# Kernel tuning notes

Measured on AMD Instinct MI355X. Metric: run time of the kernel, lower is better.

Reference implementation:

```python
"""One inference step of a hybrid chunk-causal streaming encoder (1 layer), two request groups, shared weights.

Layer: x -> RMSNorm -> ONE combined input projection whose columns are split among two parallel head groups:
  group A: multi-head latent attention (low-rank q and kv latents, decoupled rotary key), block-causal chunk mask
  group B: DSA-style sparse attention: lightweight ReLU indexer picks k = min(256, L/4) chunk-admissible keys per
           query, attention over the GATHERED keys (GQA) with a shared T5 relative-position bias
Each group output is multiplied by a SiLU gate of its width (Mamba-style widened branch), the two are concatenated
and sent through ONE output projection, plain residual add. Final RMSNorm.

Inputs:
  x_prompt (BATCH, SEQ, D_MODEL)          first SEQ frames of BATCH new streams, positions 0..SEQ-1
  x_sample (DEC_BATCH, DEC_SEQ, D_MODEL)  next frames of DEC_BATCH streams, positions PAST_LEN..PAST_LEN+DEC_SEQ-1
  cache_mla_ckv  (DEPTH, DEC_BATCH, PAST_LEN, A_KV_LORA)   normalised kv latent rows
  cache_mla_kpe  (DEPTH, DEC_BATCH, PAST_LEN, A_ROPE)      rotated decoupled key rows
  cache_dsa_k    (DEPTH, DEC_BATCH, PAST_LEN, B_KV_HEADS, B_HEAD_DIM)
  cache_dsa_v    (DEPTH, DEC_BATCH, PAST_LEN, B_KV_HEADS, B_HEAD_DIM)
  cache_dsa_kidx (DEPTH, DEC_BATCH, PAST_LEN, IDX_DIM)     indexer key rows
  weights (per-layer arrays have a leading DEPTH axis; rel_bias is shared by all layers)
Returns tuple:
  (y_prompt (BATCH, SEQ, D_MODEL), y_sample (DEC_BATCH, DEC_SEQ, D_MODEL),
   new_p_ckv (DEPTH, BATCH, SEQ, A_KV_LORA), new_p_kpe (DEPTH, BATCH, SEQ, A_ROPE),
   new_p_k (DEPTH, BATCH, SEQ, B_KV_HEADS, B_HEAD_DIM), new_p_v (same), new_p_kidx (DEPTH, BATCH, SEQ, IDX_DIM),
   new_s_ckv (DEPTH, DEC_BATCH, DEC_SEQ, A_KV_LORA), new_s_kpe (DEPTH, DEC_BATCH, DEC_SEQ, A_ROPE),
   new_s_k (DEPTH, DEC_BATCH, DEC_SEQ, B_KV_HEADS, B_HEAD_DIM), new_s_v (same),
   new_s_kidx (DEPTH, DEC_BATCH, DEC_SEQ, IDX_DIM))
"""
import math, functools
import jax, jax.numpy as jnp
from jax import lax
import numpy as np

D_MODEL = 1024
BATCH = 8
SEQ = 2048
DEPTH = 1
DEC_BATCH = 32
DEC_SEQ = 32
PAST_LEN = 4096

CHUNK = 64
Q_BLOCK = 128
EPS = 1e-6
A_HEADS = 8
A_NOPE = 64
A_ROPE = 32
A_V = 64
A_Q_LORA = 256
A_KV_LORA = 128
ROPE_THETA = 10000.0
A_WIDTH = A_HEADS * A_V
B_HEADS = 8
B_KV_HEADS = 2
B_HEAD_DIM = 64
B_WIDTH = B_HEADS * B_HEAD_DIM
IDX_HEADS = 8
IDX_DIM = 64
TOP_K_MAX = 256
N_BUCKETS = 32
MAX_DISTANCE = 128

D_MIX = A_WIDTH + B_WIDTH
SPLITS = (A_Q_LORA, A_KV_LORA, A_ROPE, A_WIDTH,
          B_WIDTH, B_KV_HEADS * B_HEAD_DIM, B_KV_HEADS * B_HEAD_DIM,
          IDX_HEADS * IDX_DIM, IDX_DIM, IDX_HEADS, B_WIDTH)
IN_WIDTH = (A_Q_LORA + A_KV_LORA + A_ROPE + A_WIDTH + B_WIDTH + 2 * B_KV_HEADS * B_HEAD_DIM
            + IDX_HEADS * IDX_DIM + IDX_DIM + IDX_HEADS + B_WIDTH)


def rmsnorm(x, g):
    xf = x.astype(jnp.float32)
    y = xf * lax.rsqrt(jnp.mean(xf * xf, axis=-1, keepdims=True) + EPS)
    return (y * g.astype(jnp.float32)).astype(x.dtype)


def rope(x, pos):
    half = A_ROPE // 2
    inv = ROPE_THETA ** (-jnp.arange(half, dtype=jnp.float32) / half)
    ang = pos.astype(jnp.float32)[:, None] * inv[None, :]
    bshape = (pos.shape[0],) + (1,) * (x.ndim - 3) + (half,)
    cos = jnp.cos(ang).reshape(bshape)
    sin = jnp.sin(ang).reshape(bshape)
    xf = x.astype(jnp.float32)
    x1, x2 = xf[..., :half], xf[..., half:]
    return jnp.concatenate([x1 * cos - x2 * sin, x1 * sin + x2 * cos], axis=-1).astype(x.dtype)


def t5_bucket(rel):
    nb = N_BUCKETS // 2
    max_exact = nb // 2
    ret = (rel > 0).astype(jnp.int32) * nb
    n = jnp.abs(rel)
    nf = jnp.maximum(n, 1).astype(jnp.float32)
    large = max_exact + (jnp.log(nf / max_exact) / math.log(MAX_DISTANCE / max_exact)
                         * (nb - max_exact)).astype(jnp.int32)
    large = jnp.minimum(large, nb - 1)
    return ret + jnp.where(n < max_exact, n, large)


def chunk_admissible(pos_q, pos_k):
    return (pos_q[:, None] // CHUNK) >= (pos_k[None, :] // CHUNK)


def project(x, pos, norm_g, w_in, q_norm_g, kv_norm_g, w_uq, w_uk):
    b, t = x.shape[0], x.shape[1]
    h = rmsnorm(x, norm_g)
    z = jnp.einsum('btd,de->bte', h, w_in)
    offs = [int(o) for o in np.cumsum(SPLITS)[:-1]]
    (c_q, c_kv, k_pe, gate_a, q_b, k_b, v_b, q_idx, k_idx, w_idx, gate_b) = jnp.split(z, offs, axis=-1)
    cq = rmsnorm(c_q, q_norm_g)
    q = jnp.einsum('btc,che->bthe', cq, w_uq)
    q_nope, q_pe = q[..., :A_NOPE], rope(q[..., A_NOPE:], pos)
    q_lat = jnp.einsum('bthn,chn->bthc', q_nope, w_uk)
    ckv = rmsnorm(c_kv, kv_norm_g)
    kpe = rope(k_pe, pos)
    q_b = q_b.reshape(b, t, B_HEADS, B_HEAD_DIM)
    k_b = k_b.reshape(b, t, B_KV_HEADS, B_HEAD_DIM)
    v_b = v_b.reshape(b, t, B_KV_HEADS, B_HEAD_DIM)
    q_idx = q_idx.reshape(b, t, IDX_HEADS, IDX_DIM)
    w_idx = w_idx * (IDX_HEADS ** -0.5)
    return q_lat, q_pe, ckv, kpe, gate_a, q_b, k_b, v_b, q_idx, k_idx, w_idx, gate_b


def mla_attend(ckv, kpe, pos_k, q_lat, q_pe, pos_q):
    s = (jnp.einsum('bthc,bsc->bhts', q_lat, ckv) + jnp.einsum('bthr,bsr->bhts', q_pe, kpe)).astype(jnp.float32)
    s = s * ((A_NOPE + A_ROPE) ** -0.5)
    s = jnp.where(chunk_admissible(pos_q, pos_k)[None, None], s, -jnp.inf)
    p = jax.nn.softmax(s, axis=-1).astype(ckv.dtype)
    return jnp.einsum('bhts,bsc->bthc', p, ckv)


def dsa_attend(k, v, k_idx, pos_k, rel_bias, n_top, q, q_idx, w_idx, pos_q):
    b, tq = q.shape[0], q.shape[1]
    dots = jnp.einsum('bthd,bsd->bths', q_idx, k_idx).astype(jnp.float32) * (IDX_DIM ** -0.5)
    score = jnp.einsum('bths,bth->bts', jax.nn.relu(dots), w_idx.astype(jnp.float32))
    score = jnp.where(chunk_admissible(pos_q, pos_k)[None], score, -jnp.inf)
    _, sel = lax.top_k(score, n_top)
    gather = jax.vmap(lambda rows, ib: rows[ib])
    k_sel = gather(k, sel)
    v_sel = gather(v, sel)
    pos_sel = pos_k[sel]
    valid = (pos_sel // CHUNK) <= (pos_q[None, :, None] // CHUNK)
    bias = rel_bias[t5_bucket(pos_sel - pos_q[None, :, None])].astype(jnp.float32)
    g = B_HEADS // B_KV_HEADS
    bias = jnp.moveaxis(bias.reshape(b, tq, n_top, B_KV_HEADS, g), 2, -1)
    qg = q.reshape(b, tq, B_KV_HEADS, g, B_HEAD_DIM)
    logits = jnp.einsum('btkgd,btjkd->btkgj', qg, k_sel).astype(jnp.float32) * (B_HEAD_DIM ** -0.5) + bias
    logits = jnp.where(valid[:, :, None, None, :], logits, -jnp.inf)
    p = jax.nn.softmax(logits, axis=-1).astype(v.dtype)
    o = jnp.einsum('btkgj,btjkd->btkgd', p, v_sel)
    return o.reshape(b, tq, B_HEADS, B_HEAD_DIM)


def sweep(fn, q_args, pos_q):
    b, t = q_args[0].shape[0], q_args[0].shape[1]
    nb = t // Q_BLOCK
    blk = lambda a: jnp.moveaxis(a.reshape((b, nb, Q_BLOCK) + a.shape[2:]), 1, 0)
    xs = tuple(blk(a) for a in q_args) + (pos_q.reshape(nb, Q_BLOCK),)
    out = lax.map(lambda args: fn(*args), xs)
    return jnp.moveaxis(out, 0, 1).reshape((b, t) + out.shape[3:])


def combine(x, o_lat, o_b, gate_a, gate_b, w_uv, w_out):
    b, t = x.shape[0], x.shape[1]
    o_a = jnp.einsum('bthc,chv->bthv', o_lat, w_uv).reshape(b, t, A_WIDTH)
    mix = jnp.concatenate([o_a * jax.nn.silu(gate_a), o_b.reshape(b, t, B_WIDTH) * jax.nn.silu(gate_b)], axis=-1)
    return x + jnp.einsum('bte,ed->btd', mix, w_out)


def setup_inputs(seed: int = 0) -> dict:
    key = jax.random.key(seed)
    ks = jax.random.split(key, 20)
    f = jnp.float32
    nrm = lambda k, shape, scale: jax.random.normal(k, shape, f) * scale
    return {
        "x_prompt": nrm(ks[0], (BATCH, SEQ, D_MODEL), 1.0),
        "x_sample": nrm(ks[1], (DEC_BATCH, DEC_SEQ, D_MODEL), 1.0),
        "cache_mla_ckv": nrm(ks[2], (DEPTH, DEC_BATCH, PAST_LEN, A_KV_LORA), 1.0),
        "cache_mla_kpe": nrm(ks[3], (DEPTH, DEC_BATCH, PAST_LEN, A_ROPE), 1.0),
        "cache_dsa_k": nrm(ks[4], (DEPTH, DEC_BATCH, PAST_LEN, B_KV_HEADS, B_HEAD_DIM), 1.0),
        "cache_dsa_v": nrm(ks[5], (DEPTH, DEC_BATCH, PAST_LEN, B_KV_HEADS, B_HEAD_DIM), 1.0),
        "cache_dsa_kidx": nrm(ks[6], (DEPTH, DEC_BATCH, PAST_LEN, IDX_DIM), 1.0),
        "norm_g": 1.0 + nrm(ks[7], (DEPTH, D_MODEL), 0.01),
        "w_in": nrm(ks[8], (DEPTH, D_MODEL, IN_WIDTH), D_MODEL ** -0.5),
        "mla_q_norm_g": 1.0 + nrm(ks[9], (DEPTH, A_Q_LORA), 0.01),
        "mla_kv_norm_g": 1.0 + nrm(ks[10], (DEPTH, A_KV_LORA), 0.01),
        "mla_w_uq": nrm(ks[11], (DEPTH, A_Q_LORA, A_HEADS, A_NOPE + A_ROPE), A_Q_LORA ** -0.5),
        "mla_w_uk": nrm(ks[12], (DEPTH, A_KV_LORA, A_HEADS, A_NOPE), A_KV_LORA ** -0.5),
        "mla_w_uv": nrm(ks[13], (DEPTH, A_KV_LORA, A_HEADS, A_V), A_KV_LORA ** -0.5),
        "rel_bias": nrm(ks[14], (N_BUCKETS, B_HEADS), 0.1),
        "w_out": nrm(ks[15], (DEPTH, D_MIX, D_MODEL), D_MIX ** -0.5),
        "final_norm_g": 1.0 + nrm(ks[16], (D_MODEL,), 0.01),
    }


def reference(x_prompt, x_sample, cache_mla_ckv, cache_mla_kpe, cache_dsa_k, cache_dsa_v, cache_dsa_kidx,
              norm_g, w_in, mla_q_norm_g, mla_kv_norm_g, mla_w_uq, mla_w_uk, mla_w_uv, rel_bias, w_out,
              final_norm_g):
    t_p = x_prompt.shape[1]
    t_s = x_sample.shape[1]
    past = cache_mla_ckv.shape[2]
    pos_p = jnp.arange(t_p, dtype=jnp.int32)
    pos_s = past + jnp.arange(t_s, dtype=jnp.int32)
    pos_all = jnp.arange(past + t_s, dtype=jnp.int32)
    n_top_p = min(TOP_K_MAX, t_p // 4)
    n_top_s = min(TOP_K_MAX, (past + t_s) // 4)

    xp, xs = x_prompt, x_sample
    p_ckv, p_kpe, p_k, p_v, p_kidx = [], [], [], [], []
    s_ckv, s_kpe, s_k, s_v, s_kidx = [], [], [], [], []
    for l in range(DEPTH):
        lw = (norm_g[l], w_in[l], mla_q_norm_g[l], mla_kv_norm_g[l], mla_w_uq[l], mla_w_uk[l])
        (q_lat, q_pe, ckv, kpe, gate_a, q_b, k_b, v_b, q_idx, k_idx, w_idx, gate_b) = project(xp, pos_p, *lw)
        o_lat = sweep(functools.partial(mla_attend, ckv, kpe, pos_p), (q_lat, q_pe), pos_p)
        o_b = sweep(functools.partial(dsa_attend, k_b, v_b, k_idx, pos_p, rel_bias, n_top_p),
                    (q_b, q_idx, w_idx), pos_p)
        xp = combine(xp, o_lat, o_b, gate_a, gate_b, mla_w_uv[l], w_out[l])
        p_ckv.append(ckv); p_kpe.append(kpe); p_k.append(k_b); p_v.append(v_b); p_kidx.append(k_idx)
        (q_lat, q_pe, ckv, kpe, gate_a, q_b, k_b, v_b, q_idx, k_idx, w_idx, gate_b) = project(xs, pos_s, *lw)
        ckv_all = jnp.concatenate([cache_mla_ckv[l], ckv], axis=1)
        kpe_all = jnp.concatenate([cache_mla_kpe[l], kpe], axis=1)
        k_all = jnp.concatenate([cache_dsa_k[l], k_b], axis=1)
        v_all = jnp.concatenate([cache_dsa_v[l], v_b], axis=1)
        kidx_all = jnp.concatenate([cache_dsa_kidx[l], k_idx], axis=1)
        o_lat = mla_attend(ckv_all, kpe_all, pos_all, q_lat, q_pe, pos_s)
        o_b = dsa_attend(k_all, v_all, kidx_all, pos_all, rel_bias, n_top_s, q_b, q_idx, w_idx, pos_s)
        xs = combine(xs, o_lat, o_b, gate_a, gate_b, mla_w_uv[l], w_out[l])
        s_ckv.append(ckv); s_kpe.append(kpe); s_k.append(k_b); s_v.append(v_b); s_kidx.append(k_idx)

    y_prompt = rmsnorm(xp, final_norm_g)
    y_sample = rmsnorm(xs, final_norm_g)
    return (y_prompt, y_sample,
            jnp.stack(p_ckv), jnp.stack(p_kpe), jnp.stack(p_k), jnp.stack(p_v), jnp.stack(p_kidx),
            jnp.stack(s_ckv), jnp.stack(s_kpe), jnp.stack(s_k), jnp.stack(s_v), jnp.stack(s_kidx))
```

## Files before the change

kernel.hip:

```cpp
#include <hip/hip_runtime.h>
#include <stdint.h>
#include <stdio.h>

typedef _Float16 h16;
typedef h16 h8 __attribute__((ext_vector_type(8)));
typedef h16 h4 __attribute__((ext_vector_type(4)));
typedef h16 h2 __attribute__((ext_vector_type(2)));
typedef float f16v __attribute__((ext_vector_type(16)));
typedef short s4v __attribute__((vector_size(8)));
typedef __attribute__((address_space(3))) s4v* lds_s4p;

#define DI __device__ __forceinline__
#define MFMA32(a, b, c) __builtin_amdgcn_mfma_f32_32x32x16_f16((a), (b), (c), 0, 0, 0)

#define NTOK 17408
#define NP 16384
#define DM 1024
#define INW 2792
#define INWP 2816
#define PAST 4096
#define SKEYS 4128
#define NBLK_THREADS 512

#define OFF_Y 0
#define OFF_P_CKV 17825792
#define OFF_P_KPE 19922944
#define OFF_P_K 20447232
#define OFF_P_V 22544384
#define OFF_P_KIDX 24641536
#define OFF_S_CKV 25690112
#define OFF_S_KPE 25821184
#define OFF_S_K 25853952
#define OFF_S_V 25985024
#define OFF_S_KIDX 26116096

#define ZC_CQ 0
#define ZC_CKV 256
#define ZC_KPE 384
#define ZC_GA 416
#define ZC_QB 928
#define ZC_KB 1440
#define ZC_VB 1568
#define ZC_QI 1696
#define ZC_KI 2208
#define ZC_WI 2272
#define ZC_GB 2280

#define LOG2E 1.4426950408889634f
#define QM_SCALE 0.14724444602590306f
#define QB_SCALE 0.18033688011112042f
#define WI_SCALE 0.04419417382415922f
#define NEGBIG (-1.0e30f)
#define RESC_T 8.0f

#define SMEM_BYTES 131072
#define SC_STRIDE_P 2048
#define SC_STRIDE_S 4160
#define MASK_W 132
#define N_ITEMS 1088

struct P {
  const float *x_p, *x_s, *c_ckv, *c_kpe, *c_k, *c_v, *c_kidx, *norm_g, *w_in, *qn_g, *kvn_g, *w_uq, *w_uk, *w_uv,
      *rel_bias, *w_out, *fn_g;
  float* out;
  h16 *hX, *CQ, *Wt_in, *Wt_out, *Wq, *Wuv, *QM, *KM, *GA, *GB, *QB, *KB, *VB, *QI, *KI, *mix, *XN;
  float *WI, *ropeC, *ropeS, *scP, *scS, *RQP;
  unsigned* counters;
};

DI int crow(int i, int hh) { return (i & 3) + 8 * (i >> 2) + 4 * hh; }
DI float wave_sum(float v) {
#pragma unroll
  for (int off = 32; off > 0; off >>= 1) v += __shfl_xor(v, off);
  return v;
}
DI float wave_max(float v) {
#pragma unroll
  for (int off = 32; off > 0; off >>= 1) v = fmaxf(v, __shfl_xor(v, off));
  return v;
}
DI float wave_min(float v) {
#pragma unroll
  for (int off = 32; off > 0; off >>= 1) v = fminf(v, __shfl_xor(v, off));
  return v;
}
DI h4 trread(const h16* p) {
  s4v r = __builtin_amdgcn_ds_read_tr16_b64_v4i16((lds_s4p)(p));
  return __builtin_bit_cast(h4, r);
}
DI h8 cat8(h4 a, h4 b) { return __builtin_shufflevector(a, b, 0, 1, 2, 3, 4, 5, 6, 7); }
typedef __attribute__((address_space(3))) h8* lds_h8p;
typedef __attribute__((address_space(3))) const char* lds_ccp;
DI unsigned lds_off(const void* p) { return (unsigned)(uintptr_t)(lds_ccp)p; }
DI h8 lds_ld8(unsigned a) { return *(lds_h8p)(uintptr_t)a; }
DI h4 lds_tr(unsigned a) { return __builtin_bit_cast(h4, __builtin_amdgcn_ds_read_tr16_b64_v4i16((lds_s4p)(uintptr_t)a)); }
DI unsigned opaque_u(unsigned x) { asm volatile("" : "+v"(x)); return x; }
DI h8 cvt8(float4 a, float4 b) {
  h8 r;
  r[0] = (h16)a.x; r[1] = (h16)a.y; r[2] = (h16)a.z; r[3] = (h16)a.w;
  r[4] = (h16)b.x; r[5] = (h16)b.y; r[6] = (h16)b.z; r[7] = (h16)b.w;
  return r;
}
DI h8 zero8() { h8 r; for (int i = 0; i < 8; ++i) r[i] = (h16)0.f; return r; }
DI float fast_exp2(float x) { return __builtin_amdgcn_exp2f(x); }
DI float silu(float x) { return x * __builtin_amdgcn_rcpf(1.f + __expf(-x)); }
DI int rope_idx(int t) { return t < NP ? (t & 2047) : 2048 + ((t - NP) & 31); }
DI int opaque_tid() { int t = threadIdx.x; asm volatile("" : "+v"(t)); return t; }
#define XB_CNT(x) (256 + 64 * (x))
#define XB_ARR(x) (256 + 64 * (16 + (x)))
#define XB_GEN(x) (256 + 64 * (32 + (x)))
#define XB_TOP (256 + 64 * 48)
#define XB_WORDS (256 + 64 * 49)
DI unsigned xb_ld(unsigned* q) { return __hip_atomic_load(q, __ATOMIC_RELAXED, __HIP_MEMORY_SCOPE_AGENT); }
struct XBar { unsigned* w; unsigned x, nloc, nx; };
DI void xcd_barrier(XBar& xb, unsigned k, char* smem) {
  asm volatile("s_waitcnt vmcnt(0)" ::: "memory");
  __syncthreads();
  volatile unsigned* bc = (volatile unsigned*)(smem + SMEM_BYTES - 64);
  if (threadIdx.x == 0) {
    if (k == 1u) {
      const unsigned G = gridDim.x;
      unsigned sum, nxx;
      do {
        sum = 0u; nxx = 0u;
        for (int j = 0; j < 16; ++j) { const unsigned c = xb_ld(&xb.w[XB_CNT(j)]); sum += c; nxx += (c != 0u); }
        if (sum != G) __builtin_amdgcn_s_sleep(2);
      } while (sum != G);
      bc[0] = xb_ld(&xb.w[XB_CNT(xb.x)]);
      bc[1] = nxx;
    }
  }
  if (k == 1u) {
    __syncthreads();
    xb.nloc = (unsigned)__builtin_amdgcn_readfirstlane((int)bc[0]);
    xb.nx = (unsigned)__builtin_amdgcn_readfirstlane((int)bc[1]);
  }
  if (threadIdx.x == 0) {
    const unsigned old = __hip_atomic_fetch_add(&xb.w[XB_ARR(xb.x)], 1u, __ATOMIC_RELAXED, __HIP_MEMORY_SCOPE_AGENT);
    if (old + 1u == k * xb.nloc) {
      __builtin_amdgcn_fence(__ATOMIC_RELEASE, "agent");
      asm volatile("s_waitcnt vmcnt(0)" ::: "memory");
      __hip_atomic_fetch_add(&xb.w[XB_TOP], 1u, __ATOMIC_RELAXED, __HIP_MEMORY_SCOPE_AGENT);
      while (xb_ld(&xb.w[XB_TOP]) < k * xb.nx) __builtin_amdgcn_s_sleep(1);
      __hip_atomic_store(&xb.w[XB_GEN(xb.x)], k, __ATOMIC_RELAXED, __HIP_MEMORY_SCOPE_AGENT);
    } else {
      while (xb_ld(&xb.w[XB_GEN(xb.x)]) < k) __builtin_amdgcn_s_sleep(1);
    }
    __builtin_amdgcn_fence(__ATOMIC_ACQUIRE, "agent");
    asm volatile("s_waitcnt vmcnt(0)" ::: "memory");
  }
  __syncthreads();
}
DI void grid_barrier(unsigned* bar, unsigned target) {
  asm volatile("s_waitcnt vmcnt(0)" ::: "memory");
  __syncthreads();
  if (threadIdx.x == 0) {
    __builtin_amdgcn_fence(__ATOMIC_RELEASE, "agent");
    asm volatile("s_waitcnt vmcnt(0)" ::: "memory");
    __hip_atomic_fetch_add(bar, 1u, __ATOMIC_RELAXED, __HIP_MEMORY_SCOPE_AGENT);
    while (__hip_atomic_load(bar, __ATOMIC_RELAXED, __HIP_MEMORY_SCOPE_AGENT) < target) __builtin_amdgcn_s_sleep(2);
    __builtin_amdgcn_fence(__ATOMIC_ACQUIRE, "agent");
    asm volatile("s_waitcnt vmcnt(0)" ::: "memory");
  }
  __syncthreads();
}
typedef float f2v __attribute__((ext_vector_type(2)));
DI float max3f(float a, float b, float c) {
  float d;
  asm("v_max3_f32 %0, %1, %2, %3" : "=v"(d) : "v"(a), "v"(b), "v"(c));
  return d;
}
DI float xhalf_max(float x) {
  const auto r = __builtin_amdgcn_permlane32_swap(__float_as_uint(x), __float_as_uint(x), false, false);
  float d;
  asm("v_max_f32 %0, %1, %2" : "=v"(d) : "v"(__uint_as_float(r[0])), "v"(__uint_as_float(r[1])));
  return d;
}
DI void mfma_settle() {
  __builtin_amdgcn_sched_barrier(0);
  asm volatile("s_nop 7\n\ts_nop 7");
  __builtin_amdgcn_sched_barrier(0);
}
DI float relu1(float x) { float d; asm("v_max_f32 %0, 0, %1" : "=v"(d) : "v"(x)); return d; }
#define MASKINIT(dst, im, BIT, nbv) asm volatile("v_bfe_i32 %0, %1, " #BIT ", 1\n\tv_and_b32 %0, %0, %2" : "=&v"(dst) : "v"(im), "v"(nbv))
#define MASKINIT16(S, im, nbv)                                                                                  \
  { float _t;                                                                                                   \
    MASKINIT(_t, im, 0, nbv); S[0] = _t; MASKINIT(_t, im, 1, nbv); S[1] = _t; MASKINIT(_t, im, 2, nbv); S[2] = _t;     \
    MASKINIT(_t, im, 3, nbv); S[3] = _t; MASKINIT(_t, im, 8, nbv); S[4] = _t; MASKINIT(_t, im, 9, nbv); S[5] = _t;     \
    MASKINIT(_t, im, 10, nbv); S[6] = _t; MASKINIT(_t, im, 11, nbv); S[7] = _t; MASKINIT(_t, im, 16, nbv); S[8] = _t;  \
    MASKINIT(_t, im, 17, nbv); S[9] = _t; MASKINIT(_t, im, 18, nbv); S[10] = _t; MASKINIT(_t, im, 19, nbv); S[11] = _t; \
    MASKINIT(_t, im, 24, nbv); S[12] = _t; MASKINIT(_t, im, 25, nbv); S[13] = _t; MASKINIT(_t, im, 26, nbv); S[14] = _t; \
    MASKINIT(_t, im, 27, nbv); S[15] = _t; }
DI void pin8(const h8& v) { asm volatile("" ::"v"(v)); }
DI void pinf(const float& v) { asm volatile("" ::"v"(v)); }
DI void wavebar() { asm volatile("s_waitcnt lgkmcnt(0)" ::: "memory"); }

__constant__ float c_inv_freq[16] = {1.000000000e+00f, 5.623413324e-01f, 3.162277639e-01f, 1.778279394e-01f,
                                     1.000000015e-01f, 5.623413250e-02f, 3.162277490e-02f, 1.778279431e-02f,
                                     9.999999776e-03f, 5.623413250e-03f, 3.162277630e-03f, 1.778279431e-03f,
                                     1.000000047e-03f, 5.623413017e-04f, 3.162277571e-04f, 1.778279402e-04f};

DI void sincos_acc(float angf, float* so, float* co) {
  const double a = (double)angf;
  const double q = rint(a * 0.6366197723675814);
  double t = fma(-q, 1.5707963267948966, a);
  t = fma(-q, 6.123233995736766e-17, t);
  const int qi = ((int)q) & 3;
  const double t2 = t * t;
  double sn = -1.0 / 1307674368000.0;
  sn = fma(sn, t2, 1.0 / 6227020800.0);
  sn = fma(sn, t2, -1.0 / 39916800.0);
  sn = fma(sn, t2, 1.0 / 362880.0);
  sn = fma(sn, t2, -1.0 / 5040.0);
  sn = fma(sn, t2, 1.0 / 120.0);
  sn = fma(sn, t2, -1.0 / 6.0);
  sn = fma(sn * t2, t, t);
  double cs = 1.0 / 20922789888000.0;
  cs = fma(cs, t2, -1.0 / 87178291200.0);
  cs = fma(cs, t2, 1.0 / 479001600.0);
  cs = fma(cs, t2, -1.0 / 3628800.0);
  cs = fma(cs, t2, 1.0 / 40320.0);
  cs = fma(cs, t2, -1.0 / 720.0);
  cs = fma(cs, t2, 1.0 / 24.0);
  cs = fma(cs, t2, -0.5);
  cs = fma(cs, t2, 1.0);
  double s, c;
  if (qi == 0) { s = sn; c = cs; }
  else if (qi == 1) { s = cs; c = -sn; }
  else if (qi == 2) { s = -sn; c = -cs; }
  else { s = -cs; c = sn; }
  *so = (float)s; *co = (float)c;
}

DI void transpose_to_h(const float* __restrict__ src, int K, int N, int Npad, h16* __restrict__ dst, char* smem) {
  float* tile = (float*)smem;
  const int tid = opaque_tid();
  const int ktn = K / 64, ntn = Npad / 64;
  for (int tix = blockIdx.x; tix < ktn * ntn; tix += gridDim.x) {
    const int k0 = (tix / ntn) * 64, n0 = (tix % ntn) * 64;
    {
      const int nn = tid & 63;
#pragma unroll
      for (int i = 0; i < 8; ++i) {
        const int kk = (tid >> 6) + 8 * i;
        const int n = n0 + nn;
        tile[kk * 65 + nn] = (n < N) ? src[(size_t)(k0 + kk) * N + n] : 0.f;
      }
    }
    __syncthreads();
    {
      const int kk = tid & 63;
#pragma unroll
      for (int i = 0; i < 8; ++i) {
        const int nn = (tid >> 6) + 8 * i;
        dst[(size_t)(n0 + nn) * K + k0 + kk] = (h16)tile[kk * 65 + nn];
      }
    }
    __syncthreads();
  }
}

DI void phase0(const P& p, char* smem) {
  const int tid = opaque_tid(), lane = tid & 63, w = tid >> 6;
  const int gw = blockIdx.x * 8 + w, nw = gridDim.x * 8;
  const int gt = blockIdx.x * NBLK_THREADS + tid, nt = gridDim.x * NBLK_THREADS;
  for (int k0 = 0; gw + nw * k0 < NTOK; k0 += 5) {
    float4 v[5][4];
    float ss[5];
#pragma unroll
    for (int rr = 0; rr < 5; ++rr) {
      const int row = gw + nw * (k0 + rr);
      if (row < NTOK) {
        const float* x = row < NP ? p.x_p + (size_t)row * DM : p.x_s + (size_t)(row - NP) * DM;
#pragma unroll
        for (int i = 0; i < 4; ++i) v[rr][i] = ((const float4*)x)[lane + 64 * i];
      } else {
#pragma unroll
        for (int i = 0; i < 4; ++i) v[rr][i] = make_float4(0.f, 0.f, 0.f, 0.f);
      }
    }
#pragma unroll
    for (int rr = 0; rr < 5; ++rr) {
      float a = 0.f;
#pragma unroll
      for (int i = 0; i < 4; ++i)
        a += v[rr][i].x * v[rr][i].x + v[rr][i].y * v[rr][i].y + v[rr][i].z * v[rr][i].z + v[rr][i].w * v[rr][i].w;
      ss[rr] = a;
    }
#pragma unroll
    for (int off = 32; off > 0; off >>= 1) {
#pragma unroll
      for (int rr = 0; rr < 5; ++rr) ss[rr] += __shfl_xor(ss[rr], off);
    }
    float4 g[4];
#pragma unroll
    for (int i = 0; i < 4; ++i) g[i] = ((const float4*)p.norm_g)[lane + 64 * i];
#pragma unroll
    for (int rr = 0; rr < 5; ++rr) {
      const int row = gw + nw * (k0 + rr);
      if (row < NTOK) {
        const float rstd = rsqrtf(ss[rr] * (1.f / 1024.f) + 1e-6f);
#pragma unroll
        for (int i = 0; i < 4; ++i) {
          h4 o;
          o[0] = (h16)(v[rr][i].x * rstd * g[i].x); o[1] = (h16)(v[rr][i].y * rstd * g[i].y);
          o[2] = (h16)(v[rr][i].z * rstd * g[i].z); o[3] = (h16)(v[rr][i].w * rstd * g[i].w);
          *(h4*)(p.hX + (size_t)row * DM + (lane + 64 * i) * 4) = o;
        }
      }
    }
  }
  transpose_to_h(p.w_in, 1024, INW, INWP, p.Wt_in, smem);
  transpose_to_h(p.w_out, 1024, 1024, 1024, p.Wt_out, smem);
  for (int wt = gw; wt < 256; wt += nw) {
    const int hd = wt >> 5, k0 = ((wt >> 2) & 7) * 32, c0 = (wt & 3) * 32;
    const int r = lane & 31, hh = lane >> 5;
    f16v D;
#pragma unroll
    for (int i = 0; i < 16; ++i) D[i] = 0.f;
#pragma unroll
    for (int t = 0; t < 4; ++t) {
      const float* ap = p.w_uq + (size_t)(k0 + r) * 768 + hd * 96 + 16 * t + 8 * hh;
      const float* bp = p.w_uk + (size_t)(c0 + r) * 512 + hd * 64 + 16 * t + 8 * hh;
      const h8 a = cvt8(*(const float4*)ap, *(const float4*)(ap + 4));
      const h8 bq = cvt8(*(const float4*)bp, *(const float4*)(bp + 4));
      D = MFMA32(a, bq, D);
    }
#pragma unroll
    for (int g4 = 0; g4 < 4; ++g4) {
      const int k = k0 + 8 * g4 + 4 * hh;
      const float4 g = *(const float4*)(p.qn_g + k);
      h4 o;
      o[0] = (h16)(D[4 * g4 + 0] * g.x); o[1] = (h16)(D[4 * g4 + 1] * g.y);
      o[2] = (h16)(D[4 * g4 + 2] * g.z); o[3] = (h16)(D[4 * g4 + 3] * g.w);
      *(h4*)(p.Wq + (size_t)(hd * 128 + c0 + r) * 256 + k) = o;
    }
  }
  for (int idx = gt; idx < 256 * 256; idx += nt) {
    const int n = 1024 + (idx >> 8), k = idx & 255;
    const int hd = (n - 1024) >> 5, rr = (n - 1024) & 31;
    p.Wq[(size_t)n * 256 + k] = (h16)(p.w_uq[(size_t)k * 768 + hd * 96 + 64 + rr] * p.qn_g[k]);
  }
  for (int idx = gt; idx < 8 * 64 * 128; idx += nt) {
    const int j = idx & 7, ln = (idx >> 3) & 63, sq = (idx >> 9) & 1, dt = (idx >> 10) & 3, vt = (idx >> 12) & 1, hd = idx >> 13;
    const int v = 32 * vt + (ln & 31);
    const int c = 32 * dt + 16 * sq + 8 * (j >> 2) + 4 * (ln >> 5) + (j & 3);
    p.Wuv[idx] = (h16)p.w_uv[(size_t)c * 512 + hd * 64 + v];
  }
  for (int idx = gt; idx < 2080 * 16; idx += nt) {
    const int pi = idx >> 4, j = idx & 15;
    const int pos = pi < 2048 ? pi : PAST + (pi - 2048);
    const float ang = (float)pos * c_inv_freq[j];
    float s, c;
    sincos_acc(ang, &s, &c);
    p.ropeC[idx] = c; p.ropeS[idx] = s;
  }
}

template <int BM, int BN, int WGM, int WGN>
DI void gemm_tile(const h16* __restrict__ A, int lda, const h16* __restrict__ B, int ldb, int K, int m0, int n0,
                  char* smem) {
  constexpr int LS = 72, TS = 136;
  constexpr int TM = BM / WGM, TN = BN / WGN, MI = TM / 32, NI = TN / 32;
  constexpr int ACH = BM * 8 / NBLK_THREADS, BCH = BN * 8 / NBLK_THREADS;
  h16* sA = (h16*)smem;
  h16* sB = sA + 2 * BM * LS;
  const int tid = opaque_tid(), lane = tid & 63, w = tid >> 6;
  const int wm = w / WGN, wn = w % WGN;
  const int r = lane & 31, hh = lane >> 5;
  f16v acc[MI][NI];
#pragma unroll
  for (int mi = 0; mi < MI; ++mi)
#pragma unroll
    for (int ni = 0; ni < NI; ++ni)
#pragma unroll
      for (int i = 0; i < 16; ++i) acc[mi][ni][i] = 0.f;
  h8 ra[ACH], rb[BCH];
  const int KT = K / 64;
#define GLOAD(kt)                                                                                   \
  {                                                                                                 \
    _Pragma("unroll") for (int i = 0; i < ACH; ++i) {                                               \
      const int q = tid + NBLK_THREADS * i;                                                         \
      ra[i] = *(const h8*)(A + (size_t)(m0 + (q >> 3)) * lda + (kt) * 64 + (q & 7) * 8);            \
    }                                                                                               \
    _Pragma("unroll") for (int i = 0; i < BCH; ++i) {                                               \
      const int q = tid + NBLK_THREADS * i;                                                         \
      rb[i] = *(const h8*)(B + (size_t)(n0 + (q >> 3)) * ldb + (kt) * 64 + (q & 7) * 8);            \
    }                                                                                               \
  }
#define SSTORE(buf)                                                                                 \
  {                                                                                                 \
    _Pragma("unroll") for (int i = 0; i < ACH; ++i) {                                               \
      const int q = tid + NBLK_THREADS * i;                                                         \
      *(h8*)(sA + ((buf) * BM + (q >> 3)) * LS + (q & 7) * 8) = ra[i];                              \
    }                                                                                               \
    _Pragma("unroll") for (int i = 0; i < BCH; ++i) {                                               \
      const int q = tid + NBLK_THREADS * i;                                                         \
      *(h8*)(sB + ((buf) * BN + (q >> 3)) * LS + (q & 7) * 8) = rb[i];                              \
    }                                                                                               \
  }
  GLOAD(0);
  SSTORE(0);
  __syncthreads();
  int buf = 0;
  for (int kt = 0; kt < KT; ++kt) {
    if (kt + 1 < KT) GLOAD(kt + 1);
    const h16* a_base = sA + (buf * BM + wm * TM + r) * LS + 8 * hh;
    const h16* b_base = sB + (buf * BN + wn * TN + r) * LS + 8 * hh;
#pragma unroll
    for (int t = 0; t < 4; ++t) {
      h8 af[MI], bf[NI];
#pragma unroll
      for (int mi = 0; mi < MI; ++mi) af[mi] = *(const h8*)(a_base + mi * 32 * LS + t * 16);
#pragma unroll
      for (int ni = 0; ni < NI; ++ni) bf[ni] = *(const h8*)(b_base + ni * 32 * LS + t * 16);
#pragma unroll
      for (int mi = 0; mi < MI; ++mi)
#pragma unroll
        for (int ni = 0; ni < NI; ++ni) acc[mi][ni] = MFMA32(bf[ni], af[mi], acc[mi][ni]);
    }
    if (kt + 1 < KT) SSTORE(buf ^ 1);
    __syncthreads();
    buf ^= 1;
  }
#undef GLOAD
#undef SSTORE
  h16* T = (h16*)smem;
#pragma unroll
  for (int mi = 0; mi < MI; ++mi)
#pragma unroll
    for (int ni = 0; ni < NI; ++ni)
#pragma unroll
      for (int g4 = 0; g4 < 4; ++g4) {
        h4 o;
#pragma unroll
        for (int jj = 0; jj < 4; ++jj) o[jj] = (h16)acc[mi][ni][4 * g4 + jj];
        *(h4*)(T + (wm * TM + mi * 32 + r) * TS + wn * TN + ni * 32 + 8 * g4 + 4 * hh) = o;
      }
  __syncthreads();
}

template <int OP>
DI void epi_simple(const h16* T, int m0, h16* dst, int ld, int col0, int tid) {
  h8 v[8];
#pragma unroll
  for (int it = 0; it < 8; ++it) {
    const int q = tid + NBLK_THREADS * it;
    v[it] = *(const h8*)(T + (q >> 4) * 136 + (q & 15) * 8);
  }
#pragma unroll
  for (int it = 0; it < 8; ++it) {
    const int q = tid + NBLK_THREADS * it;
    h8 o;
#pragma unroll
    for (int e = 0; e < 8; ++e) {
      const float x = (float)v[it][e];
      o[e] = (OP == 1) ? (h16)silu(x) : (OP == 2) ? (h16)(x * QB_SCALE) : v[it][e];
    }
    *(h8*)(dst + (size_t)(m0 + (q >> 4)) * ld + col0 + (q & 15) * 8) = o;
  }
}
DI float4 f4_lo(h8 v) { return make_float4((float)v[0], (float)v[1], (float)v[2], (float)v[3]); }
DI float4 f4_hi(h8 v) { return make_float4((float)v[4], (float)v[5], (float)v[6], (float)v[7]); }
typedef float f32x4 __attribute__((ext_vector_type(4)));
typedef __attribute__((address_space(3))) unsigned* lds_u32p;
DI int g8_lds_byte(int r, int c) {
  const int st = (r >> 4) * 2 + (c >> 5), rr = r & 15, cc = c & 31, ob = rr * 64 + cc * 2;
  return st * 1024 + (ob ^ (((ob >> 9) & 1) << 5));
}
DI void g8_stage_rc(int b, int& R, int& C) {
  const int st = b / 1024, sb = b % 1024, swz = sb ^ (((sb >> 9) & 1) << 5);
  R = (st >> 1) * 16 + swz / 64;
  C = (st & 1) * 32 + (swz % 64) / 2;
}
#define G8_HT (128 * 64)
DI void gemm8_mainloop(const h16* __restrict__ A, const h16* __restrict__ Bt, int K, int brow, int bcol, char* smem,
                       f32x4 (&acc)[2][2][4][2]) {
  h16* shm = (h16*)smem;
  const int tid = opaque_tid();
  const int wid = tid >> 6, lane = tid & 63, wr = wid >> 2, wc = wid & 3, fr = lane & 15, fq = lane >> 4;
  int so[2];
#pragma unroll
  for (int i = 0; i < 2; ++i) { int R, C; g8_stage_rc(tid * 16 + i * 8192, R, C); so[i] = R * K + C; }
#define G8_SA(b, h) (shm + ((b) * 2 + (h)) * G8_HT)
#define G8_SB(b, h) (shm + (4 + (b) * 2 + (h)) * G8_HT)
#define G8_STAGE(Pp, BASE, br, kt)                                                                        \
  do {                                                                                                    \
    const h16* _bp = (BASE) + (size_t)(br) * K + (kt) * 64;                              \
    _Pragma("unroll") for (int _i = 0; _i < 2; ++_i) {                                                    \
      const h16* _g = _bp + so[_i];                                                                       \
      __builtin_amdgcn_global_load_lds((const unsigned*)_g,                                               \
                                       (lds_u32p)((char*)(Pp) + tid * 16 + _i * 8192), 16, 0, 0);         \
    }                                                                                                     \
  } while (0)
#define G8_LDA(dst, b, h)                                                                                 \
  _Pragma("unroll") for (int m = 0; m < 4; ++m) _Pragma("unroll") for (int k = 0; k < 2; ++k)             \
    dst[m][k] = *(const h8*)((const char*)G8_SA(b, h) + g8_lds_byte(wr * 64 + m * 16 + fr, k * 32 + fq * 8))
#define G8_LDB(dst, b, h)                                                                                 \
  _Pragma("unroll") for (int n = 0; n < 2; ++n) _Pragma("unroll") for (int k = 0; k < 2; ++k)             \
    dst[n][k] = *(const h8*)((const char*)G8_SB(b, h) + g8_lds_byte(wc * 32 + n * 16 + fr, k * 32 + fq * 8))
#define G8_MMA(ai, bj, At, Bq)                                                                            \
  do {                                                                                                    \
    __builtin_amdgcn_s_setprio(1);                                                                        \
    _Pragma("unroll") for (int m = 0; m < 4; ++m) _Pragma("unroll") for (int n = 0; n < 2; ++n)           \
      _Pragma("unroll") for (int k = 0; k < 2; ++k)                                                       \
        acc[ai][bj][m][n] = __builtin_amdgcn_mfma_f32_16x16x32_f16(Bq[n][k], At[m][k], acc[ai][bj][m][n], 0, 0, 0); \
    __builtin_amdgcn_s_setprio(0);                                                                        \
  } while (0)
#define G8_WAIT_V(n) asm volatile("s_waitcnt vmcnt(" #n ")" ::: "memory")
#define G8_WAIT_L(n) asm volatile("s_waitcnt lgkmcnt(" #n ")" ::: "memory")
#define G8_BAR __builtin_amdgcn_s_barrier()
#define G8_SCHED __builtin_amdgcn_sched_barrier(0)
#pragma unroll
  for (int a = 0; a < 2; ++a)
#pragma unroll
    for (int b = 0; b < 2; ++b)
#pragma unroll
      for (int m = 0; m < 4; ++m)
#pragma unroll
        for (int n = 0; n < 2; ++n) acc[a][b][m][n] = f32x4{0.f, 0.f, 0.f, 0.f};
  h8 At[4][2], B0[2][2], B1[2][2];
  const int nt = K / 64;
  G8_STAGE(G8_SB(0, 0), Bt, bcol, 0); G8_STAGE(G8_SA(0, 0), A, brow, 0);
  G8_STAGE(G8_SB(0, 1), Bt, bcol + 128, 0); G8_STAGE(G8_SA(0, 1), A, brow + 128, 0);
  if (wr == 1) G8_BAR;
  G8_WAIT_V(4); G8_BAR;
  G8_STAGE(G8_SB(1, 0), Bt, bcol, 1); G8_STAGE(G8_SA(1, 0), A, brow, 1); G8_STAGE(G8_SB(1, 1), Bt, bcol + 128, 1);
  G8_WAIT_V(6); G8_BAR;
  for (int t = 0; t < nt - 2; t += 2) {
    G8_LDB(B0, 0, 0); G8_SCHED; G8_LDA(At, 0, 0); G8_STAGE(G8_SA(1, 1), A, brow + 128, t + 1);
    G8_WAIT_L(8); G8_BAR; G8_WAIT_L(0); G8_MMA(0, 0, At, B0); G8_BAR; G8_SCHED;
    G8_LDB(B1, 0, 1); G8_STAGE(G8_SB(0, 0), Bt, bcol, t + 2);
    G8_BAR; G8_WAIT_L(0); G8_MMA(0, 1, At, B1); G8_BAR;
    G8_LDA(At, 0, 1); G8_STAGE(G8_SA(0, 0), A, brow, t + 2);
    G8_BAR; G8_WAIT_L(0); G8_MMA(1, 0, At, B0); G8_BAR; G8_SCHED;
    G8_STAGE(G8_SB(0, 1), Bt, bcol + 128, t + 2);
    G8_WAIT_V(6); G8_BAR; G8_MMA(1, 1, At, B1); G8_BAR;
    G8_LDB(B0, 1, 0); G8_SCHED; G8_LDA(At, 1, 0); G8_STAGE(G8_SA(0, 1), A, brow + 128, t + 2);
    G8_WAIT_L(8); G8_BAR; G8_WAIT_L(0); G8_MMA(0, 0, At, B0); G8_BAR; G8_SCHED;
    G8_LDB(B1, 1, 1); G8_STAGE(G8_SB(1, 0), Bt, bcol, t + 3);
    G8_BAR; G8_WAIT_L(0); G8_MMA(0, 1, At, B1); G8_BAR;
    G8_LDA(At, 1, 1); G8_STAGE(G8_SA(1, 0), A, brow, t + 3);
    G8_BAR; G8_WAIT_L(0); G8_MMA(1, 0, At, B0); G8_BAR; G8_SCHED;
    G8_STAGE(G8_SB(1, 1), Bt, bcol + 128, t + 3);
    G8_WAIT_V(6); G8_BAR; G8_MMA(1, 1, At, B1); G8_BAR;
  }
  { G8_LDB(B0, 0, 0); G8_LDA(At, 0, 0); G8_STAGE(G8_SA(1, 1), A, brow + 128, nt - 1);
    G8_BAR; G8_WAIT_L(0); G8_MMA(0, 0, At, B0); G8_BAR;
    G8_LDB(B1, 0, 1); G8_BAR; G8_WAIT_L(0); G8_MMA(0, 1, At, B1); G8_BAR;
    G8_LDA(At, 0, 1); G8_WAIT_V(4); G8_BAR; G8_WAIT_L(0); G8_MMA(1, 0, At, B0); G8_MMA(1, 1, At, B1); G8_BAR; }
  { G8_LDB(B0, 1, 0); G8_LDA(At, 1, 0); G8_WAIT_V(2); G8_BAR; G8_WAIT_L(0); G8_MMA(0, 0, At, B0); G8_BAR;
    G8_LDB(B1, 1, 1); G8_WAIT_V(0); G8_BAR; G8_WAIT_L(0); G8_MMA(0, 1, At, B1); G8_BAR;
    G8_LDA(At, 1, 1); G8_BAR; G8_WAIT_L(0); G8_MMA(1, 0, At, B0); G8_MMA(1, 1, At, B1); G8_BAR; }
  if (wr == 0) G8_BAR;
#undef G8_SA
#undef G8_SB
#undef G8_STAGE
#undef G8_LDA
#undef G8_LDB
#undef G8_MMA
}

DI void p1_epilogue(const P& p, const h16* T, int m0, int n0, int nt, bool isP) {
  constexpr int TS = 136;
  const int tid = opaque_tid(), lane = tid & 63, w = tid >> 6;
  if (nt == 2) {
    for (int rr = w; rr < 256; rr += 8) {
      const int m = m0 + rr;
      const h2 v2 = *(const h2*)(T + rr * TS + 2 * lane);
      const float a = (float)v2[0], b = (float)v2[1];
      const float ss = wave_sum(a * a + b * b);
      const float rstd = rsqrtf(ss * (1.f / 128.f) + 1e-6f);
      const float2 g = *(const float2*)(p.kvn_g + 2 * lane);
      const float o0 = a * rstd * g.x, o1 = b * rstd * g.y;
      float* oc = isP ? p.out + OFF_P_CKV + (size_t)m * 128 : p.out + OFF_S_CKV + (size_t)(m - NP) * 128;
      *(float2*)(oc + 2 * lane) = make_float2(o0, o1);
      h2 o; o[0] = (h16)o0; o[1] = (h16)o1;
      *(h2*)(p.KM + (size_t)m * 160 + 2 * lane) = o;
    }
  } else if (nt >= 4 && nt <= 6) {
    epi_simple<1>(T, m0, p.GA, 512, n0 - ZC_GA, tid);
  } else if (nt >= 8 && nt <= 10) {
    epi_simple<2>(T, m0, p.QB, 512, n0 - ZC_QB, tid);
  } else if (nt >= 14 && nt <= 16) {
    epi_simple<0>(T, m0, p.QI, 512, n0 - ZC_QI, tid);
  } else if (nt >= 18 && nt <= 20) {
    epi_simple<1>(T, m0, p.GB, 512, n0 - ZC_GB, tid);
  } else {
#pragma unroll 1
    for (int it = 0; it < 8; ++it) {
      const int q = tid + NBLK_THREADS * it;
      const int row = q >> 4, ch = q & 15;
      const int col = n0 + ch * 8, m = m0 + row;
      const int ms = isP ? m : m - NP;
      const h8 v = *(const h8*)(T + row * TS + ch * 8);
      if (col < ZC_CKV) {
        *(h8*)(p.CQ + (size_t)m * 256 + col) = v;
        float ss = 0.f;
#pragma unroll
        for (int e = 0; e < 8; ++e) ss += (float)v[e] * (float)v[e];
        ss += __shfl_xor(ss, 1); ss += __shfl_xor(ss, 2); ss += __shfl_xor(ss, 4); ss += __shfl_xor(ss, 8);
        if (ch == 0) p.RQP[(size_t)m * 2 + nt] = ss;
      } else if (col < ZC_GA) {
        const int j0 = col - ZC_KPE;
        const bool hiHalf = j0 >= 16;
        const h8 u = *(const h8*)(T + row * TS + (hiHalf ? ch - 2 : ch + 2) * 8);
        const int ri = rope_idx(m) * 16 + (j0 & 15);
        const float4 c0 = *(const float4*)(p.ropeC + ri), c1 = *(const float4*)(p.ropeC + ri + 4);
        const float4 s0 = *(const float4*)(p.ropeS + ri), s1 = *(const float4*)(p.ropeS + ri + 4);
        const float cs[8] = {c0.x, c0.y, c0.z, c0.w, c1.x, c1.y, c1.z, c1.w};
        const float sn[8] = {s0.x, s0.y, s0.z, s0.w, s1.x, s1.y, s1.z, s1.w};
        float o[8];
        h8 oh;
#pragma unroll
        for (int e = 0; e < 8; ++e) {
          const float mine = (float)v[e], other = (float)u[e];
          o[e] = hiHalf ? (other * sn[e] + mine * cs[e]) : (mine * cs[e] - other * sn[e]);
          oh[e] = (h16)o[e];
        }
        float* oc = (isP ? p.out + OFF_P_KPE : p.out + OFF_S_KPE) + (size_t)ms * 32 + j0;
        *(float4*)oc = make_float4(o[0], o[1], o[2], o[3]);
        *(float4*)(oc + 4) = make_float4(o[4], o[5], o[6], o[7]);
        *(h8*)(p.KM + (size_t)m * 160 + 128 + j0) = oh;
      } else if (col < ZC_QB) {
        h8 o;
#pragma unroll
        for (int e = 0; e < 8; ++e) o[e] = (h16)silu((float)v[e]);
        *(h8*)(p.GA + (size_t)m * 512 + (col - ZC_GA)) = o;
      } else if (col < ZC_KB) {
        h8 o;
#pragma unroll
        for (int e = 0; e < 8; ++e) o[e] = (h16)((float)v[e] * QB_SCALE);
        *(h8*)(p.QB + (size_t)m * 512 + (col - ZC_QB)) = o;
      } else if (col < ZC_QI) {
        const bool isK = col < ZC_VB;
        const int c0 = col - (isK ? ZC_KB : ZC_VB);
        float* oc = (isK ? (isP ? p.out + OFF_P_K : p.out + OFF_S_K) : (isP ? p.out + OFF_P_V : p.out + OFF_S_V)) +
                    (size_t)ms * 128 + c0;
        *(float4*)oc = f4_lo(v);
        *(float4*)(oc + 4) = f4_hi(v);
        *(h8*)((isK ? p.KB : p.VB) + (size_t)m * 128 + c0) = v;
      } else if (col < ZC_KI) {
        *(h8*)(p.QI + (size_t)m * 512 + (col - ZC_QI)) = v;
      } else if (col < ZC_WI) {
        float* oc = (isP ? p.out + OFF_P_KIDX : p.out + OFF_S_KIDX) + (size_t)ms * 64 + (col - ZC_KI);
        *(float4*)oc = f4_lo(v);
        *(float4*)(oc + 4) = f4_hi(v);
        *(h8*)(p.KI + (size_t)m * 64 + (col - ZC_KI)) = v;
      } else if (col < ZC_GB) {
        float* oc = p.WI + (size_t)m * 8;
        const float4 a = f4_lo(v), b = f4_hi(v);
        *(float4*)oc = make_float4(a.x * WI_SCALE, a.y * WI_SCALE, a.z * WI_SCALE, a.w * WI_SCALE);
        *(float4*)(oc + 4) = make_float4(b.x * WI_SCALE, b.y * WI_SCALE, b.z * WI_SCALE, b.w * WI_SCALE);
      } else if (col < INW) {
        h8 o;
#pragma unroll
        for (int e = 0; e < 8; ++e) o[e] = (h16)silu((float)v[e]);
        *(h8*)(p.GB + (size_t)m * 512 + (col - ZC_GB)) = o;
      }
    }
  }
}

DI void phase1(const P& p, char* smem) {
  constexpr int TS = 136;
  h16* T = (h16*)smem;
  const int ntiles = 68 * 11;
  const int xcd = blockIdx.x & 7, lb = blockIdx.x >> 3, nlb = gridDim.x >> 3;
  const int per = (ntiles + 7) >> 3;
  const int tend = (xcd * per + per) < ntiles ? (xcd * per + per) : ntiles;
  for (int L = xcd * per + lb; L < tend; L += nlb) {
    const int pg = L / 44, rem = L - pg * 44;
    const int pn = rem >> 2, mt = pg * 4 + (rem & 3);
    const int m0 = mt * 256;
    const bool isP = mt < 64;
    f32x4 acc[2][2][4][2];
    gemm8_mainloop(p.hX, p.Wt_in, DM, m0, pn * 256, smem, acc);
    __syncthreads();
    const int tid = opaque_tid();
    const int wid = tid >> 6, lane = tid & 63, wr = wid >> 2, wc = wid & 3, fr = lane & 15, fq = lane >> 4;
#pragma unroll
    for (int bj = 0; bj < 2; ++bj) {
#pragma unroll
      for (int ai = 0; ai < 2; ++ai)
#pragma unroll
        for (int m = 0; m < 4; ++m)
#pragma unroll
          for (int n = 0; n < 2; ++n)
          {
            h4 o;
#pragma unroll
            for (int jj = 0; jj < 4; ++jj) o[jj] = (h16)acc[ai][bj][m][n][jj];
            *(h4*)(T + (ai * 128 + wr * 64 + m * 16 + fr) * TS + wc * 32 + n * 16 + fq * 4) = o;
          }
      __syncthreads();
      p1_epilogue(p, T, m0, pn * 256 + bj * 128, pn * 2 + bj, isP);
      __syncthreads();
    }
  }
}

DI size_t qm_index(int m, int hd, int d) {
  return ((((size_t)(m >> 5) * 8 + hd) * 10 + (d >> 4)) * 64 + (((d >> 3) & 1) * 32 + (m & 31))) * 8 + (d & 7);
}
DI void phase1b(const P& p, char* smem) {
  constexpr int TS = 136;
  h16* T = (h16*)smem;
  float* rq = (float*)(smem + 128 * 1024 - 2048);
  const int ntiles = 68 * 5;
  for (int tile = blockIdx.x; tile < ntiles; tile += gridDim.x) {
    const int mt = tile / 5, pn = tile % 5;
    const int m0 = mt * 256;
    f32x4 acc[2][2][4][2];
    gemm8_mainloop(p.CQ, p.Wq, 256, m0, pn * 256, smem, acc);
    __syncthreads();
    const int tid = opaque_tid();
    if (tid < 256) {
      const float2 pp = *(const float2*)(p.RQP + (size_t)(m0 + tid) * 2);
      rq[tid] = rsqrtf((pp.x + pp.y) * (1.f / 256.f) + 1e-6f) * QM_SCALE;
    }
    const int wid = tid >> 6, lane = tid & 63, wr = wid >> 2, wc = wid & 3, fr = lane & 15, fq = lane >> 4;
#pragma unroll
    for (int bj = 0; bj < 2; ++bj) {
      const int nt = pn * 2 + bj;
#pragma unroll
      for (int ai = 0; ai < 2; ++ai)
#pragma unroll
        for (int m = 0; m < 4; ++m)
#pragma unroll
          for (int n = 0; n < 2; ++n)
          {
            h4 o;
#pragma unroll
            for (int jj = 0; jj < 4; ++jj) o[jj] = (h16)acc[ai][bj][m][n][jj];
            *(h4*)(T + (ai * 128 + wr * 64 + m * 16 + fr) * TS + wc * 32 + n * 16 + fq * 4) = o;
          }
      __syncthreads();
#pragma unroll 2
      for (int it = 0; it < 8; ++it) {
        const int q = tid + NBLK_THREADS * it;
        const int row = q >> 4, ch = q & 15;
        const int m = m0 + row;
        const float sc = rq[row];
        const h8 v = *(const h8*)(T + row * TS + ch * 8);
        h8 o;
        int hd, d0;
        if (nt < 8) {
          hd = nt; d0 = ch * 8;
#pragma unroll
          for (int e = 0; e < 8; ++e) o[e] = (h16)((float)v[e] * sc);
        } else {
          hd = (nt - 8) * 4 + (ch >> 2);
          const int j0 = (ch & 3) * 8;
          d0 = 128 + j0;
          const bool hiHalf = j0 >= 16;
          const h8 u = *(const h8*)(T + row * TS + (hiHalf ? ch - 2 : ch + 2) * 8);
          const int ri = rope_idx(m) * 16 + (j0 & 15);
          const float4 c0 = *(const float4*)(p.ropeC + ri), c1 = *(const float4*)(p.ropeC + ri + 4);
          const float4 s0 = *(const float4*)(p.ropeS + ri), s1 = *(const float4*)(p.ropeS + ri + 4);
          const float cs[8] = {c0.x, c0.y, c0.z, c0.w, c1.x, c1.y, c1.z, c1.w};
          const float sn[8] = {s0.x, s0.y, s0.z, s0.w, s1.x, s1.y, s1.z, s1.w};
#pragma unroll
          for (int e = 0; e < 8; ++e) {
            const float mine = (float)v[e] * sc, other = (float)u[e] * sc;
            o[e] = (h16)(hiHalf ? (other * sn[e] + mine * cs[e]) : (mine * cs[e] - other * sn[e]));
          }
        }
        *(h8*)(p.QM + qm_index(m, hd, d0)) = o;
      }
      __syncthreads();
    }
  }
}

template <bool SAMPLE>
DI void mla_item(const P& p, int b, int tok0, int nkeys, char* smem, const int tid, unsigned* ctr, int& nxt) {
  constexpr int KS = 168;
  h16* sK = (h16*)smem;
  const int lane = tid & 63, w = tid >> 6;
  const int r = lane & 31, hh = lane >> 5;
  const int i16 = lane & 15, q4 = i16 >> 2, p4 = i16 & 3, blk = (lane >> 4) & 1;

  h8 qf[10];
  {
    const h16* qp = p.QM + ((size_t)((tok0 >> 5) * 8 + w) * 10 * 64 + lane) * 8;
#pragma unroll
    for (int t = 0; t < 10; ++t) qf[t] = *(const h8*)(qp + t * 512);
  }
  f16v O[4];
#pragma unroll
  for (int dt = 0; dt < 4; ++dt)
#pragma unroll
    for (int i = 0; i < 16; ++i) O[dt][i] = 0.f;
  float m = NEGBIG, l = 0.f;

  h8 sh[3];
  float4 sf[3][2];
  const int NT = (nkeys + 63) >> 6;

#define MLA_GLOAD(kt)                                                                                          \
  {                                                                                                            \
    _Pragma("unroll") for (int i = 0; i < 3; ++i) {                                                            \
      const int q = tid + NBLK_THREADS * i;                                                                    \
      const int row = q / 20, cc = q % 20;                                                                     \
      const int s = (kt) * 64 + row;                                                                           \
      if (q < 1280) {                                                                                          \
        if (!SAMPLE) {                                                                                         \
          sh[i] = *(const h8*)(p.KM + (size_t)(b * 2048 + s) * 160 + cc * 8);                                  \
        } else {                                                                                               \
          if (s < PAST) {                                                                                      \
            const float* src = (cc < 16) ? p.c_ckv + ((size_t)(b * PAST + s) * 128 + cc * 8)                   \
                                         : p.c_kpe + ((size_t)(b * PAST + s) * 32 + (cc - 16) * 8);            \
            sf[i][0] = *(const float4*)src; sf[i][1] = *(const float4*)(src + 4);                              \
          } else if (s < SKEYS) {                                                                              \
            sf[i][0] = __builtin_bit_cast(float4, *(const h8*)(p.KM + (size_t)(NP + b * 32 + (s - PAST)) * 160 + cc * 8)); \
          } else {                                                                                             \
            sf[i][0] = make_float4(0.f, 0.f, 0.f, 0.f);                                                        \
          }                                                                                                    \
        }                                                                                                      \
      }                                                                                                        \
    }                                                                                                          \
  }
#define MLA_SSTORE(kt, buf)                                                                                    \
  {                                                                                                            \
    _Pragma("unroll") for (int i = 0; i < 3; ++i) {                                                            \
      const int q = tid + NBLK_THREADS * i;                                                                    \
      const int row = q / 20, cc = q % 20;                                                                     \
      const int s = (kt) * 64 + row;                                                                           \
      if (q < 1280) {                                                                                          \
        h8 v;                                                                                                  \
        if (SAMPLE) v = (s < PAST) ? cvt8(sf[i][0], sf[i][1]) : __builtin_bit_cast(h8, sf[i][0]);              \
        else v = sh[i];                                                                                        \
        *(h8*)(sK + ((buf) * 64 + row) * KS + cc * 8) = v;                                                     \
      }                                                                                                        \
    }                                                                                                          \
  }

  if constexpr (!SAMPLE) {
  constexpr unsigned TB = 64 * KS * 2;
  unsigned goffb[3], loffb[3];
#pragma unroll
  for (int i = 0; i < 3; ++i) {
    const int q = tid + NBLK_THREADS * i;
    const int row = q / 20, cc = q % 20;
    goffb[i] = (unsigned)(row * 160 + cc * 8) * 2u;
    loffb[i] = (unsigned)(row * KS + cc * 8) * 2u;
  }
  const char* kmb = (const char*)(p.KM + (size_t)b * 2048 * 160);
  const unsigned sKo = lds_off(sK);
  const unsigned ka_off = sKo + (unsigned)(r * KS + 8 * hh) * 2u;
  const unsigned vb_off = sKo + (unsigned)((4 * hh + q4) * KS + 16 * blk + 4 * p4) * 2u;
#define MLAP_GLOAD(kt)                                                                                   \
  {                                                                                                      \
    const char* _src = kmb + (size_t)(kt) * (64 * 160 * 2);                                              \
    _Pragma("unroll") for (int i = 0; i < 3; ++i)                                                        \
      if (i < 2 || tid < 256) sh[i] = *(const h8*)(_src + goffb[i]);                                     \
  }
#define MLAP_SSTORE(buf)                                                                                 \
  {                                                                                                      \
    const unsigned _dst = sKo + (unsigned)(buf) * TB;                                                    \
    _Pragma("unroll") for (int i = 0; i < 3; ++i)                                                        \
      if (i < 2 || tid < 256) *(lds_h8p)(uintptr_t)(_dst + loffb[i]) = sh[i];                            \
  }
#define HS_VL(f, kv)                                                                                     \
  vf[(f) & 3] = cat8(lds_tr((kv) + (((f) >> 2) * 16 * KS + 32 * ((f) & 3)) * 2),                         \
                     lds_tr((kv) + (((f) >> 2) * 16 * KS + 32 * ((f) & 3) + 8 * KS) * 2));
#define HS_FILL(s, Sc, pbc)                                                                              \
  if ((s) < 16) {                                                                                        \
    const float e = fast_exp2(Sc[(s) & 15] - m);                                                         \
    Sc[(s) & 15] = e;                                                                                    \
    if ((s) & 1) rs1 += e; else rs0 += e;                                                                \
  }                                                                                                      \
  if ((s) >= 3 && ((s) & 1)) {                                                                           \
    const int _j = (((s) - 3) / 2) & 7;                                                                  \
    pbc[_j >> 2][2 * (_j & 3)] = (h16)Sc[2 * _j];                                                        \
    pbc[_j >> 2][2 * (_j & 3) + 1] = (h16)Sc[2 * _j + 1];                                                \
  }
#define MLAP_HALFSTEP(Sc, Sx, pbp, pbc, kq, kv, chk)                                                     \
  {                                                                                                      \
    float rs0 = 0.f, rs1 = 0.f, mx = NEGBIG;                                                             \
    h8 ka[3], vf[4];                                                                                     \
    _Pragma("unroll") for (int t = 0; t < 3; ++t) ka[t] = lds_ld8((kq) + 32 * t);                        \
    _Pragma("unroll") for (int i = 0; i < 16; ++i) Sx[i] = 0.f;                                          \
    _Pragma("unroll") for (int t = 0; t < 10; ++t) {                                                     \
      Sx = MFMA32(ka[t % 3], qf[t], Sx);                                                                 \
      if (t + 3 < 10) ka[t % 3] = lds_ld8((kq) + 32 * (t + 3));                                          \
      if (t >= 6) { HS_VL(t - 6, kv) }                                                                   \
      HS_FILL(t, Sc, pbc)                                                                                \
      __builtin_amdgcn_sched_barrier(0);                                                                 \
    }                                                                                                    \
    _Pragma("unroll") for (int f = 0; f < 8; ++f) {                                                      \
      O[f & 3] = MFMA32(vf[f & 3], pbp[f >> 2], O[f & 3]);                                               \
      if (f + 4 < 8) { HS_VL(f + 4, kv) }                                                                \
      HS_FILL(10 + f, Sc, pbc)                                                                           \
      if (f == 3) mx = max3f(mx, Sx[0], Sx[1]);                                                          \
      if (f == 4) mx = max3f(mx, Sx[2], Sx[3]);                                                          \
      if (f == 5) { mx = max3f(mx, Sx[4], Sx[5]); mx = max3f(mx, Sx[6], Sx[7]); }                        \
      if (f == 6) { mx = max3f(mx, Sx[8], Sx[9]); mx = max3f(mx, Sx[10], Sx[11]); }                      \
      if (f == 7) { mx = max3f(mx, Sx[12], Sx[13]); mx = max3f(mx, Sx[14], Sx[15]); }                    \
      __builtin_amdgcn_sched_barrier(0);                                                                 \
    }                                                                                                    \
    l += rs0 + rs1;                                                                                      \
    if (chk) {                                                                                           \
      mx = xhalf_max(mx);                                                                                \
      if (__any(mx > m + RESC_T)) {   \
        const float mn = fmaxf(m, mx);                                                                   \
        const float alpha = fast_exp2(m - mn);                                                           \
        m = mn;                                                                                          \
        l *= alpha;                                                                                      \
        const h16 ah = (h16)alpha;                                                                       \
        _Pragma("unroll") for (int g = 0; g < 2; ++g)                                                    \
          _Pragma("unroll") for (int jj = 0; jj < 8; ++jj) pbc[g][jj] *= ah;                             \
        _Pragma("unroll") for (int dt = 0; dt < 4; ++dt)                                                 \
          _Pragma("unroll") for (int i = 0; i < 16; ++i) O[dt][i] *= alpha;                              \
      }                                                                                                  \
    }                                                                                                    \
  }
  MLAP_GLOAD(0);
#pragma unroll
  for (int t = 0; t < 10; ++t) pin8(qf[t]);
  MLAP_SSTORE(0);
  if (NT > 1) { MLAP_GLOAD(1); MLAP_SSTORE(1); }
  __syncthreads();
  f16v SA, SB;
  h8 pbA[2], pbB[2];
  pbA[0] = zero8(); pbA[1] = zero8(); pbB[0] = zero8(); pbB[1] = zero8();
  {
#pragma unroll
    for (int i = 0; i < 16; ++i) SA[i] = 0.f;
#pragma unroll
    for (int t = 0; t < 10; ++t) SA = MFMA32(lds_ld8(ka_off + 32 * t), qf[t], SA);
    mfma_settle();
    float mx = max3f(SA[0], SA[1], SA[2]);
#pragma unroll
    for (int i = 3; i < 15; i += 2) mx = max3f(mx, SA[i], SA[i + 1]);
    mx = fmaxf(mx, SA[15]);
    m = xhalf_max(mx);
  }
  for (int kt = 0; kt < NT; ++kt) {
    const bool more = kt + 1 < NT;
    if (kt + 2 < NT) MLAP_GLOAD(kt + 2);
    const unsigned bc = (unsigned)(kt & 3) * TB, bn = (unsigned)((kt + 1) & 3) * TB;
    const unsigned bp = (kt > 0) ? (unsigned)((kt - 1) & 3) * TB + 32u * KS * 2u : 0u;
    {
      const unsigned kq = opaque_u(ka_off + bc + 32u * KS * 2u), kv = opaque_u(vb_off + bp);
      MLAP_HALFSTEP(SA, SB, pbB, pbA, kq, kv, true);
    }
    {
      const unsigned kq = opaque_u(ka_off + bn), kv = opaque_u(vb_off + bc);
      MLAP_HALFSTEP(SB, SA, pbA, pbB, kq, kv, more);
    }
    if (kt + 2 < NT) MLAP_SSTORE((kt + 2) & 3);
    __syncthreads();
  }
  {
    const unsigned kv = opaque_u(vb_off + (unsigned)((NT - 1) & 3) * TB + 32u * KS * 2u);
    h8 vf[4];
#pragma unroll
    for (int f = 0; f < 4; ++f) { HS_VL(f, kv) }
#pragma unroll
    for (int f = 0; f < 8; ++f) {
      O[f & 3] = MFMA32(vf[f & 3], pbB[f >> 2], O[f & 3]);
      if (f + 4 < 8) { HS_VL(f + 4, kv) }
    }
  }
#undef MLAP_GLOAD
#undef MLAP_SSTORE
#undef HS_VL
#undef HS_FILL
#undef MLAP_HALFSTEP
  } else {
  MLA_GLOAD(0);
#pragma unroll
  for (int t = 0; t < 10; ++t) pin8(qf[t]);
  MLA_SSTORE(0, 0);
  __syncthreads();
  int buf = 0;
  for (int kt = 0; kt < NT; ++kt) {
    if (kt + 1 < NT) MLA_GLOAD(kt + 1);
    const bool two = (nkeys - kt * 64) > 32;
    const h16* kbase = sK + buf * 64 * KS;
    const h16* ka_ptr = kbase + r * KS + 8 * hh;
    const h16* vb_ptr = kbase + (4 * hh + q4) * KS + 16 * blk + 4 * p4;
    f16v S0, S1;
#pragma unroll
    for (int i = 0; i < 16; ++i) { S0[i] = 0.f; S1[i] = 0.f; }
    {
      h8 ka0[3], ka1[3];
#pragma unroll
      for (int t = 0; t < 3; ++t) {
        ka0[t] = *(const h8*)(ka_ptr + 16 * t);
        ka1[t] = *(const h8*)(ka_ptr + 32 * KS + 16 * t);
      }
#pragma unroll
      for (int t = 0; t < 10; ++t) {
        S0 = MFMA32(ka0[t % 3], qf[t], S0);
        S1 = MFMA32(ka1[t % 3], qf[t], S1);
        if (t + 3 < 10) {
          ka0[t % 3] = *(const h8*)(ka_ptr + 16 * (t + 3));
          ka1[t % 3] = *(const h8*)(ka_ptr + 32 * KS + 16 * (t + 3));
        }
      }
    }
    h8 vf[4];
#define MLA_VLOAD(f)                                                                   \
  {                                                                                    \
    const h16* vp = vb_ptr + ((((f) >> 3) * 32) + ((((f) >> 2) & 1) * 16)) * KS + 32 * ((f) & 3); \
    vf[(f) & 3] = cat8(trread(vp), trread(vp + 8 * KS));                               \
  }
#pragma unroll
    for (int f = 0; f < 4; ++f) MLA_VLOAD(f);
    if (!two) {
      asm volatile("" ::: "memory");
#pragma unroll
      for (int i = 0; i < 16; ++i) S1[i] = NEGBIG;
    }
    mfma_settle();
    float mx = max3f(S0[0], S0[1], S1[0]);
    mx = max3f(mx, S1[1], S0[2]);
#pragma unroll
    for (int i = 2; i < 15; ++i) mx = max3f(mx, S1[i], S0[i + 1]);
    mx = fmaxf(mx, S1[15]);
    mx = xhalf_max(mx);
    if (__any(mx > m + RESC_T)) {
      const float mn = fmaxf(m, mx);
      const float alpha = fast_exp2(m - mn);
      m = mn;
      l *= alpha;
#pragma unroll
      for (int dt = 0; dt < 4; ++dt)
#pragma unroll
        for (int i = 0; i < 16; ++i) O[dt][i] *= alpha;
    }
    {
      const f2v m2 = {m, m};
      f2v rs2 = {0.f, 0.f};
#pragma unroll
      for (int i = 0; i < 16; i += 2) {
        f2v a = {S0[i], S0[i + 1]};
        f2v b = {S1[i], S1[i + 1]};
        a -= m2; b -= m2;
        a[0] = fast_exp2(a[0]); a[1] = fast_exp2(a[1]);
        b[0] = fast_exp2(b[0]); b[1] = fast_exp2(b[1]);
        rs2 += a; rs2 += b;
        S0[i] = a[0]; S0[i + 1] = a[1]; S1[i] = b[0]; S1[i + 1] = b[1];
      }
      l += rs2[0] + rs2[1];
    }
    h8 pb[4];
#pragma unroll
    for (int g = 0; g < 4; ++g)
#pragma unroll
      for (int jj = 0; jj < 8; ++jj) pb[g][jj] = (h16)((g < 2) ? S0[8 * (g & 1) + jj] : S1[8 * (g & 1) + jj]);
#pragma unroll
    for (int f = 0; f < 16; ++f) {
      O[f & 3] = MFMA32(vf[f & 3], pb[f >> 2], O[f & 3]);
      if (f + 4 < 16) MLA_VLOAD(f + 4);
    }
#undef MLA_VLOAD
    if (kt + 1 < NT) MLA_SSTORE(kt + 1, buf ^ 1);
    __syncthreads();
    buf ^= 1;
  }
  }
#undef MLA_GLOAD
#undef MLA_SSTORE
  if (threadIdx.x == 0) nxt = (int)atomicAdd(ctr, 1u);
  const float inv = 1.f / (l + __shfl_xor(l, 32));
  f16v Y[2];
#pragma unroll
  for (int vt = 0; vt < 2; ++vt)
#pragma unroll
    for (int i = 0; i < 16; ++i) Y[vt][i] = 0.f;
#pragma unroll
  for (int dt = 0; dt < 4; ++dt) {
#pragma unroll
    for (int s = 0; s < 2; ++s) {
      h8 ob;
#pragma unroll
      for (int j = 0; j < 8; ++j) ob[j] = (h16)(O[dt][8 * s + j] * inv);
#pragma unroll
      for (int vt = 0; vt < 2; ++vt) {
        const h8 a = *(const h8*)(p.Wuv + ((size_t)((((w * 2 + vt) * 4 + dt) * 2 + s) * 64 + lane)) * 8);
        Y[vt] = MFMA32(a, ob, Y[vt]);
      }
    }
  }
  h16* Yt = (h16*)smem + w * (32 * 72);
#pragma unroll
  for (int vt = 0; vt < 2; ++vt) {
#pragma unroll
    for (int g4 = 0; g4 < 4; ++g4) {
      h4 o;
#pragma unroll
      for (int j = 0; j < 4; ++j) o[j] = (h16)Y[vt][4 * g4 + j];
      *(h4*)(Yt + r * 72 + 32 * vt + 8 * g4 + 4 * hh) = o;
    }
  }
  wavebar();
#pragma unroll
  for (int i = 0; i < 4; ++i) {
    const int q = lane + 64 * i;
    const int row = q >> 3, ch = q & 7;
    const h8 y = *(const h8*)(Yt + row * 72 + ch * 8);
    const h8 ga = *(const h8*)(p.GA + (size_t)(tok0 + row) * 512 + w * 64 + ch * 8);
    h8 o;
#pragma unroll
    for (int j = 0; j < 8; ++j) o[j] = (h16)((float)y[j] * (float)ga[j]);
    *(h8*)(p.mix + (size_t)(tok0 + row) * 1024 + w * 64 + ch * 8) = o;
  }
  __syncthreads();
}

#define SEL_CAP 256
DI int sel_bin(float v, float lo, float scale, bool degen) {
  if (degen) return v > lo ? 1023 : 0;
  int b = (int)((v - lo) * scale);
  return b > 1023 ? 1023 : b;
}
template <int NR, int NH>
DI void wave_select(const float* sc, int N, unsigned* maskrow, unsigned* hist, float* candv, int* candi, int lane,
                 float (&vpre)[NR], const float* scnext) {
  const int nwords = N >> 5;
  if (lane == 0) maskrow[nwords] = 0u;
  if (N <= 256) {
    for (int wd = lane; wd < nwords; wd += 64) maskrow[wd] = 0xffffffffu;
    return;
  }
  float v[NR];
#define SEL_LOAD(hf)                                                     \
  {                                                                      \
    _Pragma("unroll") for (int i = 0; i < NR; ++i) {                     \
      const int e = 64 * ((hf) * NR + i) + lane;                         \
      v[i] = (e < N) ? sc[e] : -INFINITY;                                \
    }                                                                    \
  }
  if (NH == 1) {
#pragma unroll
    for (int i = 0; i < NR; ++i) v[i] = vpre[i];
    if (scnext) {
#pragma unroll
      for (int i = 0; i < NR; ++i) {
        const int e = 64 * i + lane;
        vpre[i] = (e < N) ? scnext[e] : -INFINITY;
      }
    }
  }
  float lo = INFINITY, hi = -INFINITY;
#pragma unroll 1
  for (int hf = 0; hf < NH; ++hf) {
    if (NH > 1) SEL_LOAD(hf);
#pragma unroll
    for (int i = 0; i < NR; ++i) {
      hi = fmaxf(hi, v[i]);
      lo = fminf(lo, (v[i] == -INFINITY) ? INFINITY : v[i]);
    }
  }
  lo = wave_min(lo); hi = wave_max(hi);
  int need = 256;
  int T = 0, above = 0;
  float scale = 0.f;
  bool degen = false;
  bool rankmode = false;
  bool first = true;
  for (int iter = 0; iter < 64; ++iter) {
    if (!(lo < hi)) break;
    scale = 1024.f / (hi - lo);
    degen = !(scale < 1.0e37f);
    for (int i = lane; i < 1024; i += 64) hist[i] = 0u;
    wavebar();
    if (first && !degen) {
#pragma unroll 1
      for (int hf = 0; hf < NH; ++hf) {
        if (NH > 1) SEL_LOAD(hf);
#pragma unroll
        for (int i = 0; i < NR; ++i) {
          const int eb = 64 * (hf * NR + i);
          if (eb < N) {
            int bn = (int)((v[i] - lo) * scale);
            bn = bn > 1023 ? 1023 : bn;
            if (eb + 64 <= N) atomicAdd(&hist[bn], 1u);
            else if (eb + lane < N) atomicAdd(&hist[bn], 1u);
          }
        }
      }
    } else {
#pragma unroll 1
      for (int hf = 0; hf < NH; ++hf) {
        if (NH > 1) SEL_LOAD(hf);
#pragma unroll
        for (int i = 0; i < NR; ++i) {
          if (v[i] >= lo && v[i] <= hi) atomicAdd(&hist[sel_bin(v[i], lo, scale, degen)], 1u);
          if ((i & 7) == 7) __builtin_amdgcn_sched_barrier(0);
        }
      }
    }
    wavebar();
    unsigned ssum = 0;
#pragma unroll
    for (int i = 0; i < 16; ++i) ssum += hist[16 * lane + i];
    unsigned x = ssum;
#pragma unroll
    for (int off = 1; off < 64; off <<= 1) {
      const unsigned y = __shfl_down(x, off);
      if (lane + off < 64) x += y;
    }
    const unsigned sufx = x - ssum;
    const bool cross = (sufx < (unsigned)need) && (x >= (unsigned)need);
    int myT = 0, myAbove = 0, myC = 0;
    if (cross) {
      unsigned run = sufx;
      for (int i = 15; i >= 0; --i) {
        const unsigned c = hist[16 * lane + i];
        if (run + c >= (unsigned)need) { myT = 16 * lane + i; myAbove = (int)run; myC = (int)c; break; }
        run += c;
      }
    }
    const unsigned long long bal = __ballot(cross);
    const int src = bal ? (int)__builtin_ctzll(bal) : 0;
    T = __shfl(myT, src); above = __shfl(myAbove, src);
    const int cT = __shfl(myC, src);
    if (cT <= SEL_CAP) { rankmode = true; break; }
    first = false;
    need -= above;
    float nlo = INFINITY, nhi = -INFINITY;
#pragma unroll 1
    for (int hf = 0; hf < NH; ++hf) {
      if (NH > 1) SEL_LOAD(hf);
#pragma unroll
      for (int i = 0; i < NR; ++i) {
        if (v[i] >= lo && v[i] <= hi && sel_bin(v[i], lo, scale, degen) == T) { nlo = fminf(nlo, v[i]); nhi = fmaxf(nhi, v[i]); }
      }
    }
    lo = wave_min(nlo); hi = wave_max(nhi);
  }
  const int pick = rankmode ? need - above : need;
  int running = 0;
  const unsigned long long ltmask = (lane == 0) ? 0ull : (~0ull >> (64 - lane));
  const bool fastfinal = rankmode && first && !degen;
#pragma unroll 1
  for (int hf = 0; hf < NH; ++hf) {
    if (NH > 1) SEL_LOAD(hf);
    int mlo = 0, mhi = 0;
#pragma unroll
    for (int i = 0; i < NR; ++i) {
      const int eb = 64 * (hf * NR + i);
      if (eb < N) {
        const float vv = v[i];
        unsigned long long bs, bc;
        if (fastfinal) {
          int bn = (int)((vv - lo) * scale);
          bn = bn > 1023 ? 1023 : bn;
          bs = __ballot(bn > T);
          bc = __ballot(bn == T);
        } else {
          bool s = vv > hi;
          bool c;
          if (rankmode) {
            const bool inr = (vv >= lo && vv <= hi);
            const int bn = inr ? sel_bin(vv, lo, scale, degen) : -1;
            s = s || (bn > T);
            c = (bn == T);
          } else {
            c = (vv == hi);
          }
          bc = __ballot(c);
          if (!rankmode) {
            const int pos = running + __popcll(bc & ltmask);
            s = s || (c && pos < pick);
          }
          bs = __ballot(s);
        }
        if (bc != 0ull) {
          if (rankmode) {
            const bool c = (bc >> lane) & 1ull;
            const int pos = running + __popcll(bc & ltmask);
            if (c) { candv[pos] = vv; candi[pos] = eb + lane; }
          }
          running += __popcll(bc);
        }
        if (lane == i) { mlo = (int)(unsigned)bs; mhi = (int)(unsigned)(bs >> 32); }
      }
      if ((i & 7) == 7) __builtin_amdgcn_sched_barrier(0);
    }
    {
      const int wd = 2 * (hf * NR + lane);
      if (lane < NR && wd < nwords) {
        maskrow[wd] = (unsigned)mlo;
        if (wd + 1 < nwords) maskrow[wd + 1] = (unsigned)mhi;
      }
    }
  }
#undef SEL_LOAD
  if (rankmode) {
    wavebar();
    const int ncand = running;
    for (int i = lane; i < ncand; i += 64) {
      const float vi = candv[i];
      const int ii = candi[i];
      int rank = 0;
      for (int j = 0; j < ncand; ++j) {
        const float vj = candv[j];
        const int ij = candi[j];
        rank += ((vj > vi) || (vj == vi && ij < ii)) ? 1 : 0;
      }
      if (rank < pick) atomicOr(&maskrow[ii >> 5], 1u << (ii & 31));
    }
  }
  wavebar();
}

template <bool SAMPLE>
DI void dsa_item(const P& p, int b, int tok0, int qpos0, int nkeys, float* sc, int scs,
                         char* smem, const int tid, unsigned* ctr, int& nxt) {
  const int lane = tid & 63, w = tid >> 6;
  const int r = lane & 31, hh = lane >> 5;
  const int NT = (nkeys + 63) >> 6;
  unsigned* sMask = (unsigned*)(smem + 73728);
  float* sBias = (float*)(smem + 73728 + 32 * MASK_W * 4);
  if (tid < 256) sBias[tid] = p.rel_bias[tid] * LOG2E;
  float* sBT = sBias + 256;
  for (int e = tid; e < 249 * 8; e += NBLK_THREADS) {
    const int rel = (e >> 3) - 185;
    const int n = rel < 0 ? -rel : rel;
    int bk = n;
    if (n >= 8) bk = 8 + (n >= 12) + (n >= 16) + (n >= 23) + (n >= 32) + (n >= 46) + (n >= 64) + (n >= 91);
    if (rel > 0) bk += 16;
    sBT[e] = p.rel_bias[bk * 8 + (e & 7)] * LOG2E;
  }
  {
    constexpr int LS = 72;
    h16* sKI = (h16*)smem;
    const int NTA = (nkeys + 127) >> 7;
    h8 ai[4];
    {
      const int aq = ((r >> 2) & 1) * 2 + (r >> 4), ah = (r & 3) + 4 * ((r >> 3) & 1);
      const h16* qp = p.QI + ((size_t)(tok0 + 4 * w + aq) * 8 + ah) * 64 + 8 * hh;
#pragma unroll
      for (int t = 0; t < 4; ++t) ai[t] = *(const h8*)(qp + 16 * t);
    }
    float w16[16];
#pragma unroll
    for (int i = 0; i < 16; ++i)
      w16[i] = p.WI[(size_t)(tok0 + 4 * w + 2 * hh + (i >> 3)) * 8 + (i & 3) + 4 * ((i >> 2) & 1)];
    h8 sh[2];
    float4 sf[2][2];
#define KI_GLOAD(kt)                                                                                  \
  {                                                                                                   \
    _Pragma("unroll") for (int i = 0; i < 2; ++i) {                                                   \
      const int q = tid + NBLK_THREADS * i;                                                           \
      const int s = (kt) * 128 + (q >> 3), lcc = q & 7;                                               \
      if (!SAMPLE) {                                                                                  \
        sh[i] = (s < nkeys) ? *(const h8*)(p.KI + (size_t)(b * 2048 + s) * 64 + lcc * 8) : zero8();   \
      } else if (s < PAST) {                                                                          \
        const float* src = p.c_kidx + ((size_t)(b * PAST + s) * 64 + lcc * 8);                        \
        sf[i][0] = *(const float4*)src; sf[i][1] = *(const float4*)(src + 4);                         \
      } else if (s < SKEYS) {                                                                         \
        sf[i][0] = __builtin_bit_cast(float4, *(const h8*)(p.KI + (size_t)(NP + b * 32 + (s - PAST)) * 64 + lcc * 8)); \
      } else {                                                                                        \
        sf[i][0] = make_float4(0.f, 0.f, 0.f, 0.f);                                                   \
      }                                                                                               \
    }                                                                                                 \
  }
#define KI_SSTORE(kt, buf)                                                                            \
  {                                                                                                   \
    _Pragma("unroll") for (int i = 0; i < 2; ++i) {                                                   \
      const int q = tid + NBLK_THREADS * i;                                                           \
      const int s = (kt) * 128 + (q >> 3), lcc = q & 7;                                               \
      h8 v;                                                                                           \
      if (SAMPLE) v = (s < PAST) ? cvt8(sf[i][0], sf[i][1]) : __builtin_bit_cast(h8, sf[i][0]);       \
      else v = sh[i];                                                                                 \
      *(h8*)(sKI + ((buf) * 128 + (q >> 3)) * LS + lcc * 8) = v;                                      \
    }                                                                                                 \
  }
    KI_GLOAD(0);
#pragma unroll
    for (int t = 0; t < 4; ++t) pin8(ai[t]);
#pragma unroll
    for (int i = 0; i < 16; ++i) pinf(w16[i]);
    KI_SSTORE(0, 0);
    __syncthreads();
    int buf = 0;
    for (int kt = 0; kt < NTA; ++kt) {
      if (kt + 1 < NTA) KI_GLOAD(kt + 1);
      const h16* kbase = sKI + buf * 128 * LS + r * LS + 8 * hh;
#pragma unroll
      for (int sub = 0; sub < 4; ++sub) {
        const int key0 = kt * 128 + 32 * sub;
        if (key0 < nkeys) {
          f16v D;
#pragma unroll
          for (int i = 0; i < 16; ++i) D[i] = 0.f;
#pragma unroll
          for (int t = 0; t < 4; ++t) {
            const h8 bf = *(const h8*)(kbase + 32 * sub * LS + 16 * t);
            D = MFMA32(ai[t], bf, D);
          }
          mfma_settle();
          float ps0 = 0.f, ps1 = 0.f;
#pragma unroll
          for (int i = 0; i < 8; ++i) {
            ps0 = fmaf(relu1(D[i]), w16[i], ps0);
            ps1 = fmaf(relu1(D[8 + i]), w16[8 + i], ps1);
          }
          float* so = sc + (size_t)(4 * w + 2 * hh) * scs + key0 + r;
          so[0] = ps0;
          so[scs] = ps1;
        }
      }
      if (kt + 1 < NTA) KI_SSTORE(kt + 1, buf ^ 1);
      __syncthreads();
      buf ^= 1;
    }
#undef KI_GLOAD
#undef KI_SSTORE
  }
    constexpr int LS = 136;
    h16* sKb = (h16*)smem;
    h16* sVb = sKb + 2 * 64 * LS;
    const int kv = w >> 2, ql = 8 * (w & 3) + (r >> 2), g = r & 3, head = 4 * kv + g;
    const int i16 = lane & 15, q4 = i16 >> 2, p4 = i16 & 3, blk = (lane >> 4) & 1;
    const int tq = tok0 + ql;
    const int pq = qpos0 + ql;
    h8 qf[4];
#define DSA_QLOAD                                                                  \
    {                                                                              \
      const h16* qp = p.QB + (size_t)tq * 512 + head * 64 + 8 * hh;                \
      _Pragma("unroll") for (int t = 0; t < 4; ++t) qf[t] = *(const h8*)(qp + 16 * t); \
    }
    if (!SAMPLE) DSA_QLOAD;
    h8 sh[4];
    float4 sf[4][2];
#define KV_GLOAD(kt)                                                                                   \
  {                                                                                                    \
    _Pragma("unroll") for (int i = 0; i < 4; ++i) {                                                    \
      const int q = tid + NBLK_THREADS * i;                                                            \
      const int row = q >> 5, cc = q & 31, c16 = cc & 15;                                              \
      const int s = (kt) * 64 + row;                                                                   \
      if (!SAMPLE) {                                                                                   \
        sh[i] = *(const h8*)(((cc < 16) ? p.KB : p.VB) + (size_t)(b * 2048 + s) * 128 + c16 * 8);      \
      } else if (s < PAST) {                                                                           \
        const float* src = ((cc < 16) ? p.c_k : p.c_v) + ((size_t)(b * PAST + s) * 128 + c16 * 8);     \
        sf[i][0] = *(const float4*)src; sf[i][1] = *(const float4*)(src + 4);                          \
      } else if (s < SKEYS) {                                                                          \
        sf[i][0] = __builtin_bit_cast(float4, *(const h8*)(((cc < 16) ? p.KB : p.VB) + (size_t)(NP + b * 32 + (s - PAST)) * 128 + c16 * 8)); \
      } else {                                                                                         \
        sf[i][0] = make_float4(0.f, 0.f, 0.f, 0.f);                                                    \
      }                                                                                                \
    }                                                                                                  \
  }
#define KV_SSTORE(kt, buf)                                                                             \
  {                                                                                                    \
    _Pragma("unroll") for (int i = 0; i < 4; ++i) {                                                    \
      const int q = tid + NBLK_THREADS * i;                                                            \
      const int row = q >> 5, cc = q & 31, c16 = cc & 15;                                              \
      const int s = (kt) * 64 + row;                                                                   \
      h8 v;                                                                                            \
      if (SAMPLE) v = (s < PAST) ? cvt8(sf[i][0], sf[i][1]) : __builtin_bit_cast(h8, sf[i][0]);        \
      else v = sh[i];                                                                                  \
      *(h8*)(((cc < 16) ? sKb : sVb) + ((buf) * 64 + row) * LS + c16 * 8) = v;                         \
    }                                                                                                  \
  }
    if (!SAMPLE) KV_GLOAD(0);
  __syncthreads();
  {
    unsigned* hist = (unsigned*)(smem + w * 8192);
    float* candv = (float*)(smem + w * 8192 + 4096);
    int* candi = (int*)(smem + w * 8192 + 4096 + 1024);
    constexpr int SNR = SAMPLE ? 33 : 32;
    float vpre[SNR];
    if (!SAMPLE && nkeys > 256) {
#pragma unroll
      for (int i = 0; i < SNR; ++i) {
        const int e = 64 * i + lane;
        vpre[i] = (e < nkeys) ? sc[(size_t)(4 * w) * scs + e] : -INFINITY;
      }
    } else {
#pragma unroll
      for (int i = 0; i < SNR; ++i) vpre[i] = 0.f;
    }
#pragma unroll 1
    for (int qw = 0; qw < 4; ++qw) {
      const int ql = 4 * w + qw;
      wave_select<SNR, SAMPLE ? 2 : 1>(sc + (size_t)ql * scs, nkeys, sMask + ql * MASK_W, hist, candv, candi, lane, vpre,
                                      (qw < 3) ? sc + (size_t)(ql + 1) * scs : (const float*)nullptr);
    }
  }
  __syncthreads();
  {
    const float bias_far = sBias[15 * 8 + head];
    f16v O[2];
#pragma unroll
    for (int dt = 0; dt < 2; ++dt)
#pragma unroll
      for (int i = 0; i < 16; ++i) O[dt][i] = 0.f;
    float m = -1.0e29f, l = 0.f;
    if (SAMPLE) { DSA_QLOAD; KV_GLOAD(0); }
#undef DSA_QLOAD
#pragma unroll
    for (int t = 0; t < 4; ++t) pin8(qf[t]);
    KV_SSTORE(0, 0);
    __syncthreads();
    int buf = 0;
    for (int kt = 0; kt < NT; ++kt) {
      if (kt + 1 < NT) KV_GLOAD(kt + 1);
      const h16* ka_ptr = sKb + buf * 64 * LS + 64 * kv + r * LS + 8 * hh;
      const h16* vb_ptr = sVb + buf * 64 * LS + 64 * kv + (4 * hh + q4) * LS + 16 * blk + 4 * p4;
      const bool nearb = (qpos0 - (kt * 64 + 63)) < 91;
      const unsigned mw0 = sMask[ql * MASK_W + kt * 2] >> (4 * hh);
      const unsigned mw1 = sMask[ql * MASK_W + kt * 2 + 1] >> (4 * hh);
      f16v S0, S1;
      const int nb = __float_as_int(NEGBIG);
      const int im0 = (int)~mw0, im1 = (int)~mw1;
      const float boff = nearb ? 0.f : bias_far;
      MASKINIT16(S0, im0, nb);
      MASKINIT16(S1, im1, nb);
      asm volatile("s_nop 1");
      if (nearb) {
        const float* bt = sBT + (kt * 64 + 4 * hh - pq + 185) * 8 + head;
#pragma unroll
        for (int i = 0; i < 16; ++i) {
          S0[i] += bt[((i & 3) + 8 * (i >> 2)) * 8];
          S1[i] += bt[(32 + (i & 3) + 8 * (i >> 2)) * 8];
        }
      }
      {
        h8 ka0[2], ka1[2];
#pragma unroll
        for (int t = 0; t < 2; ++t) {
          ka0[t] = *(const h8*)(ka_ptr + 16 * t);
          ka1[t] = *(const h8*)(ka_ptr + 32 * LS + 16 * t);
        }
#pragma unroll
        for (int t = 0; t < 4; ++t) {
          S0 = MFMA32(ka0[t & 1], qf[t], S0);
          S1 = MFMA32(ka1[t & 1], qf[t], S1);
          if (t + 2 < 4) {
            ka0[t & 1] = *(const h8*)(ka_ptr + 16 * (t + 2));
            ka1[t & 1] = *(const h8*)(ka_ptr + 32 * LS + 16 * (t + 2));
          }
        }
      }
      h8 vf[4];
#define DSA_VLOAD(f)                                                                              \
  {                                                                                               \
    const h16* vp = vb_ptr + ((((f) >> 2) * 32) + ((((f) >> 1) & 1) * 16)) * LS + 32 * ((f) & 1); \
    vf[(f) & 3] = cat8(trread(vp), trread(vp + 8 * LS));                                          \
  }
#pragma unroll
      for (int f = 0; f < 4; ++f) DSA_VLOAD(f);
      mfma_settle();
      float mx = max3f(S0[0], S0[1], S1[0]);
      mx = max3f(mx, S1[1], S0[2]);
#pragma unroll
      for (int i = 2; i < 15; ++i) mx = max3f(mx, S1[i], S0[i + 1]);
      mx = fmaxf(mx, S1[15]);
      mx = xhalf_max(mx) + boff;
      if (__any(mx > m + RESC_T)) {
        const float mn = fmaxf(m, mx);
        const float alpha = fast_exp2(m - mn);
        m = mn;
        l *= alpha;
#pragma unroll
        for (int dt = 0; dt < 2; ++dt)
#pragma unroll
          for (int i = 0; i < 16; ++i) O[dt][i] *= alpha;
      }
      {
        const float msub = m - boff;
        const f2v m2 = {msub, msub};
        f2v rs2 = {0.f, 0.f};
#pragma unroll
        for (int i = 0; i < 16; i += 2) {
          f2v a = {S0[i], S0[i + 1]};
          f2v c = {S1[i], S1[i + 1]};
          a -= m2; c -= m2;
          a[0] = fast_exp2(a[0]); a[1] = fast_exp2(a[1]);
          c[0] = fast_exp2(c[0]); c[1] = fast_exp2(c[1]);
          rs2 += a; rs2 += c;
          S0[i] = a[0]; S0[i + 1] = a[1]; S1[i] = c[0]; S1[i + 1] = c[1];
        }
        l += rs2[0] + rs2[1];
      }
      h8 pb[4];
#pragma unroll
      for (int gg = 0; gg < 4; ++gg)
#pragma unroll
        for (int jj = 0; jj < 8; ++jj) pb[gg][jj] = (h16)((gg < 2) ? S0[8 * (gg & 1) + jj] : S1[8 * (gg & 1) + jj]);
#pragma unroll
      for (int f = 0; f < 8; ++f) {
        O[f & 1] = MFMA32(vf[f & 3], pb[f >> 1], O[f & 1]);
        if (f + 4 < 8) DSA_VLOAD(f + 4);
      }
#undef DSA_VLOAD
      if (kt + 1 < NT) KV_SSTORE(kt + 1, buf ^ 1);
      __syncthreads();
      buf ^= 1;
    }
#undef KV_GLOAD
#undef KV_SSTORE
    if (threadIdx.x == 0) nxt = (int)atomicAdd(ctr, 1u);
    const float inv = 1.f / (l + __shfl_xor(l, 32));
    h16* Ot = (h16*)smem + w * (8 * 264);
    {
      const int q8 = r >> 2;
#pragma unroll
      for (int dt = 0; dt < 2; ++dt) {
#pragma unroll
        for (int g4 = 0; g4 < 4; ++g4) {
          h4 o;
#pragma unroll
          for (int j = 0; j < 4; ++j) o[j] = (h16)(O[dt][4 * g4 + j] * inv);
          *(h4*)(Ot + q8 * 264 + g * 64 + 32 * dt + 8 * g4 + 4 * hh) = o;
        }
      }
    }
    wavebar();
#pragma unroll
    for (int i = 0; i < 4; ++i) {
      const int q = lane + 64 * i;
      const int row = q >> 5, ch = q & 31;
      const int tk = tok0 + 8 * (w & 3) + row;
      const h8 y = *(const h8*)(Ot + row * 264 + ch * 8);
      const h8 gb = *(const h8*)(p.GB + (size_t)tk * 512 + kv * 256 + ch * 8);
      h8 o;
#pragma unroll
      for (int j = 0; j < 8; ++j) o[j] = (h16)((float)y[j] * (float)gb[j]);
      *(h8*)(p.mix + (size_t)tk * 1024 + 512 + kv * 256 + ch * 8) = o;
    }
  }
  __syncthreads();
}

#define ITEMS_PER_Q 136
DI void phase2(const P& p, char* smem, int cidx = 0) {
  volatile int& s_item = *(volatile int*)(smem + SMEM_BYTES - 16);
  const int xq = blockIdx.x & 7;
  unsigned* ctr = &p.counters[cidx * 8 + xq];
  if (threadIdx.x == 0) s_item = (int)atomicAdd(ctr, 1u);
  __syncthreads();
  int item = s_item;
  while (item < ITEMS_PER_Q) {
    int nxt = 0;
    const int tid = opaque_tid();
    if (item < 4) {
      const int b = xq + 8 * item;
      mla_item<true>(p, b, NP + b * 32, SKEYS, smem, tid, ctr, nxt);
    } else if (item < 8) {
      const int b = xq + 8 * (item - 4);
      dsa_item<true>(p, b, NP + b * 32, PAST, SKEYS, p.scS + (size_t)b * 32 * SC_STRIDE_S, SC_STRIDE_S, smem, tid, ctr, nxt);
    } else {
      const int k = item - 8;
      const int kind = k & 1, sub = (k >> 1) & 1, b = xq, c = 31 - (k >> 2);
      const int tok0 = b * 2048 + c * 64 + sub * 32;
      const int nkeys = 64 * (c + 1);
      if (kind == 0) mla_item<false>(p, b, tok0, nkeys, smem, tid, ctr, nxt);
      else dsa_item<false>(p, b, tok0, c * 64 + sub * 32, nkeys, p.scP + (size_t)blockIdx.x * 32 * SC_STRIDE_P,
                           SC_STRIDE_P, smem, tid, ctr, nxt);
    }
    if (threadIdx.x == 0) s_item = nxt;
    __syncthreads();
    item = s_item;
    __syncthreads();
  }
}

template <int BM>
DI void p3_epilogue(const P& p, const h16* T, int m0, int n0) {
  constexpr int TS = 136;
  const int tid = opaque_tid();
  constexpr int NIT = BM / 32;
  float4 x0[NIT], x1[NIT];
#pragma unroll
  for (int it = 0; it < NIT; ++it) {
    const int q = tid + NBLK_THREADS * it;
    const int m = m0 + (q >> 4), n = n0 + (q & 15) * 8;
    const float* xr = (m < NP ? p.x_p + (size_t)m * DM : p.x_s + (size_t)(m - NP) * DM) + n;
    x0[it] = *(const float4*)xr; x1[it] = *(const float4*)(xr + 4);
  }
#pragma unroll
  for (int it = 0; it < NIT; ++it) {
    const int q = tid + NBLK_THREADS * it;
    const int row = q >> 4, ch = q & 15;
    const int m = m0 + row, n = n0 + ch * 8;
    const h8 v = *(const h8*)(T + row * TS + ch * 8);
    h8 o;
    o[0] = (h16)(x0[it].x + (float)v[0]); o[1] = (h16)(x0[it].y + (float)v[1]);
    o[2] = (h16)(x0[it].z + (float)v[2]); o[3] = (h16)(x0[it].w + (float)v[3]);
    o[4] = (h16)(x1[it].x + (float)v[4]); o[5] = (h16)(x1[it].y + (float)v[5]);
    o[6] = (h16)(x1[it].z + (float)v[6]); o[7] = (h16)(x1[it].w + (float)v[7]);
    *(h8*)(p.XN + (size_t)m * DM + n) = o;
  }
}
DI void phase3(const P& p, char* smem) {
  constexpr int TS = 136;
  h16* T = (h16*)smem;
  for (int tile = blockIdx.x; tile < 256; tile += gridDim.x) {
    const int xcd = tile & 7, idx = tile >> 3;
    const int mt = xcd * 8 + (idx >> 2), pn = idx & 3;
    const int m0 = mt * 256;
    f32x4 acc[2][2][4][2];
    gemm8_mainloop(p.mix, p.Wt_out, DM, m0, pn * 256, smem, acc);
    __syncthreads();
    const int tid = opaque_tid();
    const int wid = tid >> 6, lane = tid & 63, wr = wid >> 2, wc = wid & 3, fr = lane & 15, fq = lane >> 4;
#pragma unroll
    for (int bj = 0; bj < 2; ++bj) {
#pragma unroll
      for (int ai = 0; ai < 2; ++ai)
#pragma unroll
        for (int m = 0; m < 4; ++m)
#pragma unroll
          for (int n = 0; n < 2; ++n)
          {
            h4 o;
#pragma unroll
            for (int jj = 0; jj < 4; ++jj) o[jj] = (h16)acc[ai][bj][m][n][jj];
            *(h4*)(T + (ai * 128 + wr * 64 + m * 16 + fr) * TS + wc * 32 + n * 16 + fq * 4) = o;
          }
      __syncthreads();
      p3_epilogue<256>(p, T, m0, pn * 256 + bj * 128);
      __syncthreads();
    }
  }
  for (int tile = blockIdx.x; tile < 128; tile += gridDim.x) {
    const int m0 = NP + (tile >> 3) * 64, n0 = (tile & 7) * 128;
    gemm_tile<64, 128, 2, 4>(p.mix, 1024, p.Wt_out, 1024, 1024, m0, n0, smem);
    p3_epilogue<64>(p, T, m0, n0);
    __syncthreads();
  }
}

DI void phase4(const P& p) {
  const int tid = opaque_tid(), lane = tid & 63, w = tid >> 6;
  const int gw = blockIdx.x * 8 + w, nw = gridDim.x * 8;
  for (int k0 = 0; gw + nw * k0 < NTOK; k0 += 5) {
    h4 v[5][4];
    float ss[5];
#pragma unroll
    for (int rr = 0; rr < 5; ++rr) {
      const int row = gw + nw * (k0 + rr);
#pragma unroll
      for (int k = 0; k < 4; ++k) {
        if (row < NTOK) v[rr][k] = *(const h4*)(p.XN + (size_t)row * DM + 4 * lane + 256 * k);
        else { v[rr][k][0] = (h16)0.f; v[rr][k][1] = (h16)0.f; v[rr][k][2] = (h16)0.f; v[rr][k][3] = (h16)0.f; }
      }
    }
#pragma unroll
    for (int rr = 0; rr < 5; ++rr) {
      float a = 0.f;
#pragma unroll
      for (int k = 0; k < 4; ++k)
#pragma unroll
        for (int e = 0; e < 4; ++e) a += (float)v[rr][k][e] * (float)v[rr][k][e];
      ss[rr] = a;
    }
#pragma unroll
    for (int off = 32; off > 0; off >>= 1) {
#pragma unroll
      for (int rr = 0; rr < 5; ++rr) ss[rr] += __shfl_xor(ss[rr], off);
    }
    float4 g[4];
#pragma unroll
    for (int k = 0; k < 4; ++k) g[k] = *(const float4*)(p.fn_g + 4 * lane + 256 * k);
#pragma unroll
    for (int rr = 0; rr < 5; ++rr) {
      const int row = gw + nw * (k0 + rr);
      if (row < NTOK) {
        const float rstd = rsqrtf(ss[rr] * (1.f / 1024.f) + 1e-6f);
        float* o = p.out + (size_t)row * DM;
#pragma unroll
        for (int k = 0; k < 4; ++k)
          *(float4*)(o + 4 * lane + 256 * k) = make_float4((float)v[rr][k][0] * rstd * g[k].x, (float)v[rr][k][1] * rstd * g[k].y,
                                                           (float)v[rr][k][2] * rstd * g[k].z, (float)v[rr][k][3] * rstd * g[k].w);
      }
    }
  }
}

__global__ void __launch_bounds__(NBLK_THREADS) mega_kernel(P p) {
  __shared__ __attribute__((aligned(16))) char smem[SMEM_BYTES];
  XBar xb;
  xb.w = p.counters;
  xb.x = (unsigned)__builtin_amdgcn_s_getreg((3 << 11) | 20) & 0xFu;
  xb.nloc = 0u; xb.nx = 0u;
  if (threadIdx.x == 0) __hip_atomic_fetch_add(&xb.w[XB_CNT(xb.x)], 1u, __ATOMIC_RELAXED, __HIP_MEMORY_SCOPE_AGENT);
  phase0(p, smem);
  xcd_barrier(xb, 1u, smem);
  phase1(p, smem);
  xcd_barrier(xb, 2u, smem);
  phase1b(p, smem);
  xcd_barrier(xb, 3u, smem);
  phase2(p, smem);
  xcd_barrier(xb, 4u, smem);
  phase3(p, smem);
  xcd_barrier(xb, 5u, smem);
  phase4(p);
}

extern "C" void kernel_launch(void* const* d_in, const int* in_sizes, int n_in, void* d_out, int out_size, void* d_ws,
                              size_t ws_size, hipStream_t stream) {
  P p{};
  p.x_p = (const float*)d_in[0];
  p.x_s = (const float*)d_in[1];
  p.c_ckv = (const float*)d_in[2];
  p.c_kpe = (const float*)d_in[3];
  p.c_k = (const float*)d_in[4];
  p.c_v = (const float*)d_in[5];
  p.c_kidx = (const float*)d_in[6];
  p.norm_g = (const float*)d_in[7];
  p.w_in = (const float*)d_in[8];
  p.qn_g = (const float*)d_in[9];
  p.kvn_g = (const float*)d_in[10];
  p.w_uq = (const float*)d_in[11];
  p.w_uk = (const float*)d_in[12];
  p.w_uv = (const float*)d_in[13];
  p.rel_bias = (const float*)d_in[14];
  p.w_out = (const float*)d_in[15];
  p.fn_g = (const float*)d_in[16];
  p.out = (float*)d_out;

  char* ws = (char*)d_ws;
  size_t off = 0;
  auto carve = [&](size_t bytes) {
    char* r = ws + off;
    off += (bytes + 255) & ~(size_t)255;
    return r;
  };
  p.counters = (unsigned*)carve(XB_WORDS * 4);
  p.hX = (h16*)carve((size_t)NTOK * DM * 2);
  p.mix = p.hX;
  p.scP = (float*)carve((size_t)256 * 32 * SC_STRIDE_P * 4);
  p.CQ = (h16*)carve((size_t)NTOK * 256 * 2);
  p.Wt_in = (h16*)carve((size_t)INWP * DM * 2);
  p.Wt_out = (h16*)carve((size_t)DM * DM * 2);
  p.Wq = (h16*)carve((size_t)1280 * 256 * 2);
  p.Wuv = (h16*)carve((size_t)8 * 64 * 128 * 2);
  p.QM = (h16*)carve((size_t)NTOK * 1280 * 2);
  p.XN = (h16*)carve((size_t)NTOK * DM * 2);
  p.KM = (h16*)carve((size_t)NTOK * 160 * 2);
  p.GA = (h16*)carve((size_t)NTOK * 512 * 2);
  p.GB = (h16*)carve((size_t)NTOK * 512 * 2);
  p.QB = (h16*)carve((size_t)NTOK * 512 * 2);
  p.KB = (h16*)carve((size_t)NTOK * 128 * 2);
  p.VB = (h16*)carve((size_t)NTOK * 128 * 2);
  p.QI = (h16*)carve((size_t)NTOK * 512 * 2);
  p.KI = (h16*)carve((size_t)NTOK * 64 * 2);
  p.WI = (float*)carve((size_t)NTOK * 8 * 4);
  p.RQP = (float*)carve((size_t)NTOK * 2 * 4);
  p.ropeC = (float*)carve((size_t)2080 * 16 * 4);
  p.ropeS = (float*)carve((size_t)2080 * 16 * 4);
  p.scS = (float*)carve((size_t)32 * 32 * SC_STRIDE_S * 4);
  if (off > ws_size) {
    fprintf(stderr, "workspace too small: need %zu have %zu\n", off, ws_size);
    return;
  }
  static int grid_blocks = 0;
  if (!grid_blocks) {
    int dev = 0, cus = 0, per_cu = 0;
    hipGetDevice(&dev);
    hipDeviceGetAttribute(&cus, hipDeviceAttributeMultiprocessorCount, dev);
    hipOccupancyMaxActiveBlocksPerMultiprocessor(&per_cu, mega_kernel, NBLK_THREADS, 0);
    if (per_cu > 1) per_cu = 1;
    grid_blocks = cus * per_cu;
    if (grid_blocks > 256) grid_blocks = 256;
  }
  hipMemsetAsync(p.counters, 0, XB_WORDS * 4, stream);
  hipLaunchKernelGGL(mega_kernel, dim3(grid_blocks), dim3(NBLK_THREADS), 0, stream, p);
}
```

Measured before the change: 617.1 us.

## Split barriers, triple-buffer GEMM, reorder attention items, and fold softmax offsets

```diff
diff --git a/kernel.hip b/kernel.hip
--- a/kernel.hip
+++ b/kernel.hip
@@ -151,6 +151,26 @@
   }
   __syncthreads();
 }
+DI void xcd_arrive(XBar& xb, unsigned k) {
+  asm volatile("s_waitcnt vmcnt(0)" ::: "memory");
+  __syncthreads();
+  if (threadIdx.x == 0) {
+    const unsigned old = __hip_atomic_fetch_add(&xb.w[XB_ARR(xb.x)], 1u, __ATOMIC_RELAXED, __HIP_MEMORY_SCOPE_AGENT);
+    if (old + 1u == k * xb.nloc) {
+      __builtin_amdgcn_fence(__ATOMIC_RELEASE, "agent");
+      asm volatile("s_waitcnt vmcnt(0)" ::: "memory");
+      __hip_atomic_fetch_add(&xb.w[XB_TOP], 1u, __ATOMIC_RELAXED, __HIP_MEMORY_SCOPE_AGENT);
+    }
+  }
+}
+DI void xcd_wait(XBar& xb, unsigned k) {
+  if (threadIdx.x == 0) {
+    while (xb_ld(&xb.w[XB_TOP]) < k * xb.nx) __builtin_amdgcn_s_sleep(1);
+    __builtin_amdgcn_fence(__ATOMIC_ACQUIRE, "agent");
+    asm volatile("s_waitcnt vmcnt(0)" ::: "memory");
+  }
+  __syncthreads();
+}
 DI void grid_barrier(unsigned* bar, unsigned target) {
   asm volatile("s_waitcnt vmcnt(0)" ::: "memory");
   __syncthreads();
@@ -181,8 +201,9 @@
   asm volatile("s_nop 7\n\ts_nop 7");
   __builtin_amdgcn_sched_barrier(0);
 }
-DI float relu1(float x) { float d; asm("v_max_f32 %0, 0, %1" : "=v"(d) : "v"(x)); return d; }
+DI float relu1(float x) { return __builtin_bit_cast(float, max(__builtin_bit_cast(int, x), 0)); }
 #define MASKINIT(dst, im, BIT, nbv) asm volatile("v_bfe_i32 %0, %1, " #BIT ", 1\n\tv_and_b32 %0, %0, %2" : "=&v"(dst) : "v"(im), "v"(nbv))
+#define MASKINITB(dst, im, BIT, nbv, basev) asm volatile("v_bfe_i32 %0, %1, " #BIT ", 1\n\tv_bfi_b32 %0, %0, %2, %3" : "=&v"(dst) : "v"(im), "v"(nbv), "v"(basev))
 #define MASKINIT16(S, im, nbv)                                                                                  \
   { float _t;                                                                                                   \
     MASKINIT(_t, im, 0, nbv); S[0] = _t; MASKINIT(_t, im, 1, nbv); S[1] = _t; MASKINIT(_t, im, 2, nbv); S[2] = _t;     \
@@ -191,6 +212,16 @@
     MASKINIT(_t, im, 17, nbv); S[9] = _t; MASKINIT(_t, im, 18, nbv); S[10] = _t; MASKINIT(_t, im, 19, nbv); S[11] = _t; \
     MASKINIT(_t, im, 24, nbv); S[12] = _t; MASKINIT(_t, im, 25, nbv); S[13] = _t; MASKINIT(_t, im, 26, nbv); S[14] = _t; \
     MASKINIT(_t, im, 27, nbv); S[15] = _t; }
+#define MASKINITB16(S, im, nbv, basev)                                                                          \
+  { float _t;                                                                                                   \
+    MASKINITB(_t, im, 0, nbv, basev); S[0] = _t; MASKINITB(_t, im, 1, nbv, basev); S[1] = _t;                   \
+    MASKINITB(_t, im, 2, nbv, basev); S[2] = _t; MASKINITB(_t, im, 3, nbv, basev); S[3] = _t;                   \
+    MASKINITB(_t, im, 8, nbv, basev); S[4] = _t; MASKINITB(_t, im, 9, nbv, basev); S[5] = _t;                   \
+    MASKINITB(_t, im, 10, nbv, basev); S[6] = _t; MASKINITB(_t, im, 11, nbv, basev); S[7] = _t;                 \
+    MASKINITB(_t, im, 16, nbv, basev); S[8] = _t; MASKINITB(_t, im, 17, nbv, basev); S[9] = _t;                 \
+    MASKINITB(_t, im, 18, nbv, basev); S[10] = _t; MASKINITB(_t, im, 19, nbv, basev); S[11] = _t;               \
+    MASKINITB(_t, im, 24, nbv, basev); S[12] = _t; MASKINITB(_t, im, 25, nbv, basev); S[13] = _t;               \
+    MASKINITB(_t, im, 26, nbv, basev); S[14] = _t; MASKINITB(_t, im, 27, nbv, basev); S[15] = _t; }
 DI void pin8(const h8& v) { asm volatile("" ::"v"(v)); }
 DI void pinf(const float& v) { asm volatile("" ::"v"(v)); }
 DI void wavebar() { asm volatile("s_waitcnt lgkmcnt(0)" ::: "memory"); }
@@ -236,28 +267,32 @@
   float* tile = (float*)smem;
   const int tid = opaque_tid();
   const int ktn = K / 64, ntn = Npad / 64;
-  for (int tix = blockIdx.x; tix < ktn * ntn; tix += gridDim.x) {
+  const int nn = tid & 63, kr = tid >> 6;
+  float rv[8];
+#define TR_LOAD(tix)                                                                    \
+  {                                                                                     \
+    const int k0 = ((tix) / ntn) * 64, n = ((tix) % ntn) * 64 + nn;                     \
+    _Pragma("unroll") for (int i = 0; i < 8; ++i)                                       \
+      rv[i] = (n < N) ? src[(size_t)(k0 + kr + 8 * i) * N + n] : 0.f;                   \
+  }
+  int tix = blockIdx.x;
+  if (tix < ktn * ntn) TR_LOAD(tix);
+  for (; tix < ktn * ntn; tix += gridDim.x) {
     const int k0 = (tix / ntn) * 64, n0 = (tix % ntn) * 64;
+#pragma unroll
+    for (int i = 0; i < 8; ++i) tile[(kr + 8 * i) * 65 + nn] = rv[i];
+    __syncthreads();
+    if (tix + (int)gridDim.x < ktn * ntn) TR_LOAD(tix + (int)gridDim.x);
     {
-      const int nn = tid & 63;
-#pragma unroll
-      for (int i = 0; i < 8; ++i) {
-        const int kk = (tid >> 6) + 8 * i;
-        const int n = n0 + nn;
-        tile[kk * 65 + nn] = (n < N) ? src[(size_t)(k0 + kk) * N + n] : 0.f;
-      }
+      const int n2 = tid >> 3, ks = tid & 7;
+      h8 o;
+#pragma unroll
+      for (int e = 0; e < 8; ++e) o[e] = (h16)tile[(ks * 8 + e) * 65 + n2];
+      *(h8*)(dst + (size_t)(n0 + n2) * K + k0 + ks * 8) = o;
     }
     __syncthreads();
-    {
-      const int kk = tid & 63;
-#pragma unroll
-      for (int i = 0; i < 8; ++i) {
-        const int nn = (tid >> 6) + 8 * i;
-        dst[(size_t)(n0 + nn) * K + k0 + kk] = (h16)tile[kk * 65 + nn];
-      }
-    }
-    __syncthreads();
-  }
+  }
+#undef TR_LOAD
 }
 
 DI void phase0(const P& p, char* smem) {
@@ -364,7 +399,7 @@
   constexpr int TM = BM / WGM, TN = BN / WGN, MI = TM / 32, NI = TN / 32;
   constexpr int ACH = BM * 8 / NBLK_THREADS, BCH = BN * 8 / NBLK_THREADS;
   h16* sA = (h16*)smem;
-  h16* sB = sA + 2 * BM * LS;
+  h16* sB = sA + 3 * BM * LS;
   const int tid = opaque_tid(), lane = tid & 63, w = tid >> 6;
   const int wm = w / WGN, wn = w % WGN;
   const int r = lane & 31, hh = lane >> 5;
@@ -375,9 +410,9 @@
     for (int ni = 0; ni < NI; ++ni)
 #pragma unroll
       for (int i = 0; i < 16; ++i) acc[mi][ni][i] = 0.f;
-  h8 ra[ACH], rb[BCH];
+  h8 raA[ACH], rbA[BCH], raB[ACH], rbB[BCH];
   const int KT = K / 64;
-#define GLOAD(kt)                                                                                   \
+#define GLOAD(kt, ra, rb)                                                                           \
   {                                                                                                 \
     _Pragma("unroll") for (int i = 0; i < ACH; ++i) {                                               \
       const int q = tid + NBLK_THREADS * i;                                                         \
@@ -388,7 +423,7 @@
       rb[i] = *(const h8*)(B + (size_t)(n0 + (q >> 3)) * ldb + (kt) * 64 + (q & 7) * 8);            \
     }                                                                                               \
   }
-#define SSTORE(buf)                                                                                 \
+#define SSTORE(buf, ra, rb)                                                                         \
   {                                                                                                 \
     _Pragma("unroll") for (int i = 0; i < ACH; ++i) {                                               \
       const int q = tid + NBLK_THREADS * i;                                                         \
@@ -399,30 +434,36 @@
       *(h8*)(sB + ((buf) * BN + (q >> 3)) * LS + (q & 7) * 8) = rb[i];                              \
     }                                                                                               \
   }
-  GLOAD(0);
-  SSTORE(0);
+#define GT_COMPUTE(buf)                                                                             \
+  {                                                                                                 \
+    const h16* a_base = sA + ((buf) * BM + wm * TM + r) * LS + 8 * hh;                              \
+    const h16* b_base = sB + ((buf) * BN + wn * TN + r) * LS + 8 * hh;                              \
+    _Pragma("unroll") for (int t = 0; t < 4; ++t) {                                                 \
+      h8 af[MI], bf[NI];                                                                            \
+      _Pragma("unroll") for (int mi = 0; mi < MI; ++mi) af[mi] = *(const h8*)(a_base + mi * 32 * LS + t * 16); \
+      _Pragma("unroll") for (int ni = 0; ni < NI; ++ni) bf[ni] = *(const h8*)(b_base + ni * 32 * LS + t * 16); \
+      _Pragma("unroll") for (int mi = 0; mi < MI; ++mi)                                             \
+        _Pragma("unroll") for (int ni = 0; ni < NI; ++ni) acc[mi][ni] = MFMA32(bf[ni], af[mi], acc[mi][ni]);   \
+    }                                                                                               \
+  }
+  GLOAD(0, raA, rbA);
+  SSTORE(0, raA, rbA);
+  if (KT > 1) GLOAD(1, raA, rbA);
+  if (KT > 2) GLOAD(2, raB, rbB);
   __syncthreads();
-  int buf = 0;
-  for (int kt = 0; kt < KT; ++kt) {
-    if (kt + 1 < KT) GLOAD(kt + 1);
-    const h16* a_base = sA + (buf * BM + wm * TM + r) * LS + 8 * hh;
-    const h16* b_base = sB + (buf * BN + wn * TN + r) * LS + 8 * hh;
-#pragma unroll
-    for (int t = 0; t < 4; ++t) {
-      h8 af[MI], bf[NI];
-#pragma unroll
-      for (int mi = 0; mi < MI; ++mi) af[mi] = *(const h8*)(a_base + mi * 32 * LS + t * 16);
-#pragma unroll
-      for (int ni = 0; ni < NI; ++ni) bf[ni] = *(const h8*)(b_base + ni * 32 * LS + t * 16);
-#pragma unroll
-      for (int mi = 0; mi < MI; ++mi)
-#pragma unroll
-        for (int ni = 0; ni < NI; ++ni) acc[mi][ni] = MFMA32(bf[ni], af[mi], acc[mi][ni]);
-    }
-    if (kt + 1 < KT) SSTORE(buf ^ 1);
+  for (int kt = 0; kt < KT; kt += 2) {
+    GT_COMPUTE(kt % 3);
+    if (kt + 1 < KT) SSTORE((kt + 1) % 3, raA, rbA);
+    if (kt + 3 < KT) GLOAD(kt + 3, raA, rbA);
     __syncthreads();
-    buf ^= 1;
-  }
+    if (kt + 1 < KT) {
+      GT_COMPUTE((kt + 1) % 3);
+      if (kt + 2 < KT) SSTORE((kt + 2) % 3, raB, rbB);
+      if (kt + 4 < KT) GLOAD(kt + 4, raB, rbB);
+      __syncthreads();
+    }
+  }
+#undef GT_COMPUTE
 #undef GLOAD
 #undef SSTORE
   h16* T = (h16*)smem;
@@ -565,18 +606,30 @@
   constexpr int TS = 136;
   const int tid = opaque_tid(), lane = tid & 63, w = tid >> 6;
   if (nt == 2) {
-    for (int rr = w; rr < 256; rr += 8) {
-      const int m = m0 + rr;
-      const h2 v2 = *(const h2*)(T + rr * TS + 2 * lane);
-      const float a = (float)v2[0], b = (float)v2[1];
-      const float ss = wave_sum(a * a + b * b);
-      const float rstd = rsqrtf(ss * (1.f / 128.f) + 1e-6f);
-      const float2 g = *(const float2*)(p.kvn_g + 2 * lane);
-      const float o0 = a * rstd * g.x, o1 = b * rstd * g.y;
-      float* oc = isP ? p.out + OFF_P_CKV + (size_t)m * 128 : p.out + OFF_S_CKV + (size_t)(m - NP) * 128;
-      *(float2*)(oc + 2 * lane) = make_float2(o0, o1);
-      h2 o; o[0] = (h16)o0; o[1] = (h16)o1;
-      *(h2*)(p.KM + (size_t)m * 160 + 2 * lane) = o;
+    const float2 g = *(const float2*)(p.kvn_g + 2 * lane);
+    for (int r0 = w; r0 < 256; r0 += 32) {
+      float a[4], b[4], ss[4];
+#pragma unroll
+      for (int k = 0; k < 4; ++k) {
+        const h2 v2 = *(const h2*)(T + (r0 + 8 * k) * TS + 2 * lane);
+        a[k] = (float)v2[0]; b[k] = (float)v2[1];
+        ss[k] = a[k] * a[k] + b[k] * b[k];
+      }
+#pragma unroll
+      for (int off = 32; off > 0; off >>= 1) {
+#pragma unroll
+        for (int k = 0; k < 4; ++k) ss[k] += __shfl_xor(ss[k], off);
+      }
+#pragma unroll
+      for (int k = 0; k < 4; ++k) {
+        const int m = m0 + r0 + 8 * k;
+        const float rstd = rsqrtf(ss[k] * (1.f / 128.f) + 1e-6f);
+        const float o0 = a[k] * rstd * g.x, o1 = b[k] * rstd * g.y;
+        float* oc = isP ? p.out + OFF_P_CKV + (size_t)m * 128 : p.out + OFF_S_CKV + (size_t)(m - NP) * 128;
+        *(float2*)(oc + 2 * lane) = make_float2(o0, o1);
+        h2 o; o[0] = (h16)o0; o[1] = (h16)o1;
+        *(h2*)(p.KM + (size_t)m * 160 + 2 * lane) = o;
+      }
     }
   } else if (nt >= 4 && nt <= 6) {
     epi_simple<1>(T, m0, p.GA, 512, n0 - ZC_GA, tid);
@@ -587,7 +640,7 @@
   } else if (nt >= 18 && nt <= 20) {
     epi_simple<1>(T, m0, p.GB, 512, n0 - ZC_GB, tid);
   } else {
-#pragma unroll 1
+#pragma unroll 2
     for (int it = 0; it < 8; ++it) {
       const int q = tid + NBLK_THREADS * it;
       const int row = q >> 4, ch = q & 15;
@@ -708,7 +761,9 @@
   h16* T = (h16*)smem;
   float* rq = (float*)(smem + 128 * 1024 - 2048);
   const int ntiles = 68 * 5;
-  for (int tile = blockIdx.x; tile < ntiles; tile += gridDim.x) {
+  const int nskip = gridDim.x >= 64 ? 32 : 0;
+  if ((int)blockIdx.x < nskip) return;
+  for (int tile = blockIdx.x - nskip; tile < ntiles; tile += gridDim.x - nskip) {
     const int mt = tile / 5, pn = tile % 5;
     const int m0 = mt * 256;
     f32x4 acc[2][2][4][2];
@@ -777,7 +832,7 @@
 DI void mla_item(const P& p, int b, int tok0, int nkeys, char* smem, const int tid, unsigned* ctr, int& nxt) {
   constexpr int KS = 168;
   h16* sK = (h16*)smem;
-  const int lane = tid & 63, w = tid >> 6;
+  const int lane = tid & 63, w = __builtin_amdgcn_readfirstlane(tid >> 6);
   const int r = lane & 31, hh = lane >> 5;
   const int i16 = lane & 15, q4 = i16 >> 2, p4 = i16 & 3, blk = (lane >> 4) & 1;
 
@@ -794,6 +849,16 @@
     for (int i = 0; i < 16; ++i) O[dt][i] = 0.f;
   float m = NEGBIG, l = 0.f;
 
+  h8 wf[16], gav[4];
+#define MLA_EPI_LOADS                                                                                   \
+  {                                                                                                     \
+    _Pragma("unroll") for (int e = 0; e < 16; ++e)                                                      \
+      wf[e] = *(const h8*)(p.Wuv + ((size_t)(((w * 2 + (e & 1)) * 8 + (e >> 1)) * 64 + lane)) * 8);     \
+    _Pragma("unroll") for (int i = 0; i < 4; ++i) {                                                     \
+      const int q = lane + 64 * i;                                                                      \
+      gav[i] = *(const h8*)(p.GA + (size_t)(tok0 + (q >> 3)) * 512 + w * 64 + (q & 7) * 8);             \
+    }                                                                                                   \
+  }
   h8 sh[3];
   float4 sf[3][2];
   const int NT = (nkeys + 63) >> 6;
@@ -808,7 +873,7 @@
         if (!SAMPLE) {                                                                                         \
           sh[i] = *(const h8*)(p.KM + (size_t)(b * 2048 + s) * 160 + cc * 8);                                  \
         } else {                                                                                               \
-          if (s < PAST) {                                                                                      \
+          if ((kt) * 64 + 63 < PAST || s < PAST) {           \
             const float* src = (cc < 16) ? p.c_ckv + ((size_t)(b * PAST + s) * 128 + cc * 8)                   \
                                          : p.c_kpe + ((size_t)(b * PAST + s) * 32 + (cc - 16) * 8);            \
             sf[i][0] = *(const float4*)src; sf[i][1] = *(const float4*)(src + 4);                              \
@@ -829,7 +894,7 @@
       const int s = (kt) * 64 + row;                                                                           \
       if (q < 1280) {                                                                                          \
         h8 v;                                                                                                  \
-        if (SAMPLE) v = (s < PAST) ? cvt8(sf[i][0], sf[i][1]) : __builtin_bit_cast(h8, sf[i][0]);              \
+        if (SAMPLE) v = ((kt) * 64 + 63 < PAST || s < PAST) ? cvt8(sf[i][0], sf[i][1]) : __builtin_bit_cast(h8, sf[i][0]); \
         else v = sh[i];                                                                                        \
         *(h8*)(sK + ((buf) * 64 + row) * KS + cc * 8) = v;                                                     \
       }                                                                                                        \
@@ -867,7 +932,7 @@
                      lds_tr((kv) + (((f) >> 2) * 16 * KS + 32 * ((f) & 3) + 8 * KS) * 2));
 #define HS_FILL(s, Sc, pbc)                                                                              \
   if ((s) < 16) {                                                                                        \
-    const float e = fast_exp2(Sc[(s) & 15] - m);                                                         \
+    const float e = fast_exp2(Sc[(s) & 15]);                                                             \
     Sc[(s) & 15] = e;                                                                                    \
     if ((s) & 1) rs1 += e; else rs0 += e;                                                                \
   }                                                                                                      \
@@ -881,9 +946,8 @@
     float rs0 = 0.f, rs1 = 0.f, mx = NEGBIG;                                                             \
     h8 ka[3], vf[4];                                                                                     \
     _Pragma("unroll") for (int t = 0; t < 3; ++t) ka[t] = lds_ld8((kq) + 32 * t);                        \
-    _Pragma("unroll") for (int i = 0; i < 16; ++i) Sx[i] = 0.f;                                          \
     _Pragma("unroll") for (int t = 0; t < 10; ++t) {                                                     \
-      Sx = MFMA32(ka[t % 3], qf[t], Sx);                                                                 \
+      Sx = MFMA32(ka[t % 3], qf[t], (t == 0) ? NM : Sx);         \
       if (t + 3 < 10) ka[t % 3] = lds_ld8((kq) + 32 * (t + 3));                                          \
       if (t >= 6) { HS_VL(t - 6, kv) }                                                                   \
       HS_FILL(t, Sc, pbc)                                                                                \
@@ -903,10 +967,10 @@
     l += rs0 + rs1;                                                                                      \
     if (chk) {                                                                                           \
       mx = xhalf_max(mx);                                                                                \
-      if (__any(mx > m + RESC_T)) {   \
-        const float mn = fmaxf(m, mx);                                                                   \
-        const float alpha = fast_exp2(m - mn);                                                           \
-        m = mn;                                                                                          \
+      if (__builtin_expect(__any(mx > RESC_T), 0)) {   \
+        const float d = fmaxf(mx, 0.f);   \
+        const float alpha = fast_exp2(-d);                                                               \
+        _Pragma("unroll") for (int i = 0; i < 16; ++i) { NM[i] -= d; Sx[i] -= d; }                       \
         l *= alpha;                                                                                      \
         const h16 ah = (h16)alpha;                                                                       \
         _Pragma("unroll") for (int g = 0; g < 2; ++g)                                                    \
@@ -923,6 +987,7 @@
   if (NT > 1) { MLAP_GLOAD(1); MLAP_SSTORE(1); }
   __syncthreads();
   f16v SA, SB;
+  f16v NM;
   h8 pbA[2], pbB[2];
   pbA[0] = zero8(); pbA[1] = zero8(); pbB[0] = zero8(); pbB[1] = zero8();
   {
@@ -936,6 +1001,8 @@
     for (int i = 3; i < 15; i += 2) mx = max3f(mx, SA[i], SA[i + 1]);
     mx = fmaxf(mx, SA[15]);
     m = xhalf_max(mx);
+#pragma unroll
+    for (int i = 0; i < 16; ++i) { NM[i] = -m; SA[i] -= m; }
   }
   for (int kt = 0; kt < NT; ++kt) {
     const bool more = kt + 1 < NT;
@@ -953,6 +1020,7 @@
     if (kt + 2 < NT) MLAP_SSTORE((kt + 2) & 3);
     __syncthreads();
   }
+  MLA_EPI_LOADS;
   {
     const unsigned kv = opaque_u(vb_off + (unsigned)((NT - 1) & 3) * TB + 32u * KS * 2u);
     h8 vf[4];
@@ -1022,7 +1090,7 @@
     for (int i = 2; i < 15; ++i) mx = max3f(mx, S1[i], S0[i + 1]);
     mx = fmaxf(mx, S1[15]);
     mx = xhalf_max(mx);
-    if (__any(mx > m + RESC_T)) {
+    if (__builtin_expect(__any(mx > m + RESC_T), 0)) {
       const float mn = fmaxf(m, mx);
       const float alpha = fast_exp2(m - mn);
       m = mn;
@@ -1063,6 +1131,8 @@
     buf ^= 1;
   }
   }
+  if constexpr (SAMPLE) MLA_EPI_LOADS;
+#undef MLA_EPI_LOADS
 #undef MLA_GLOAD
 #undef MLA_SSTORE
   if (threadIdx.x == 0) nxt = (int)atomicAdd(ctr, 1u);
@@ -1081,12 +1151,12 @@
       for (int j = 0; j < 8; ++j) ob[j] = (h16)(O[dt][8 * s + j] * inv);
 #pragma unroll
       for (int vt = 0; vt < 2; ++vt) {
-        const h8 a = *(const h8*)(p.Wuv + ((size_t)((((w * 2 + vt) * 4 + dt) * 2 + s) * 64 + lane)) * 8);
-        Y[vt] = MFMA32(a, ob, Y[vt]);
-      }
-    }
-  }
-  h16* Yt = (h16*)smem + w * (32 * 72);
+        Y[vt] = MFMA32(wf[(dt * 2 + s) * 2 + vt], ob, Y[vt]);
+      }
+    }
+  }
+  h16* Yt = SAMPLE ? (h16*)(smem + 43008) + w * (32 * 72)
+                   : (h16*)(smem + ((NT + 1 + (w >> 2)) & 3) * 21504) + (w & 3) * (32 * 72);
 #pragma unroll
   for (int vt = 0; vt < 2; ++vt) {
 #pragma unroll
@@ -1103,7 +1173,7 @@
     const int q = lane + 64 * i;
     const int row = q >> 3, ch = q & 7;
     const h8 y = *(const h8*)(Yt + row * 72 + ch * 8);
-    const h8 ga = *(const h8*)(p.GA + (size_t)(tok0 + row) * 512 + w * 64 + ch * 8);
+    const h8 ga = gav[i];
     h8 o;
 #pragma unroll
     for (int j = 0; j < 8; ++j) o[j] = (h16)((float)y[j] * (float)ga[j]);
@@ -1112,6 +1182,15 @@
   __syncthreads();
 }
 
+DI unsigned wave_prefix_incl(unsigned x) {
+  x += (unsigned)__builtin_amdgcn_update_dpp(0, (int)x, 0x111, 0xf, 0xf, true);
+  x += (unsigned)__builtin_amdgcn_update_dpp(0, (int)x, 0x112, 0xf, 0xf, true);
+  x += (unsigned)__builtin_amdgcn_update_dpp(0, (int)x, 0x114, 0xf, 0xf, true);
+  x += (unsigned)__builtin_amdgcn_update_dpp(0, (int)x, 0x118, 0xf, 0xf, true);
+  x += (unsigned)__builtin_amdgcn_update_dpp(0, (int)x, 0x142, 0xa, 0xf, true);
+  x += (unsigned)__builtin_amdgcn_update_dpp(0, (int)x, 0x143, 0xc, 0xf, true);
+  return x;
+}
 #define SEL_CAP 256
 DI int sel_bin(float v, float lo, float scale, bool degen) {
   if (degen) return v > lo ? 1023 : 0;
@@ -1120,7 +1199,7 @@
 }
 template <int NR, int NH>
 DI void wave_select(const float* sc, int N, unsigned* maskrow, unsigned* hist, float* candv, int* candi, int lane,
-                 float (&vpre)[NR], const float* scnext) {
+                 float (&vpre)[NR], const float* scnext, float rowlo, float rowhi) {
   const int nwords = N >> 5;
   if (lane == 0) maskrow[nwords] = 0u;
   if (N <= 256) {
@@ -1146,17 +1225,8 @@
       }
     }
   }
-  float lo = INFINITY, hi = -INFINITY;
-#pragma unroll 1
-  for (int hf = 0; hf < NH; ++hf) {
-    if (NH > 1) SEL_LOAD(hf);
-#pragma unroll
-    for (int i = 0; i < NR; ++i) {
-      hi = fmaxf(hi, v[i]);
-      lo = fminf(lo, (v[i] == -INFINITY) ? INFINITY : v[i]);
-    }
-  }
-  lo = wave_min(lo); hi = wave_max(hi);
+  float lo = __builtin_bit_cast(float, __builtin_amdgcn_readfirstlane(__builtin_bit_cast(int, rowlo)));
+  float hi = __builtin_bit_cast(float, __builtin_amdgcn_readfirstlane(__builtin_bit_cast(int, rowhi)));
   int need = 256;
   int T = 0, above = 0;
   float scale = 0.f;
@@ -1164,26 +1234,43 @@
   bool rankmode = false;
   bool first = true;
   for (int iter = 0; iter < 64; ++iter) {
-    if (!(lo < hi)) break;
+    if (__builtin_expect(!(lo < hi), 0)) break;
     scale = 1024.f / (hi - lo);
     degen = !(scale < 1.0e37f);
-    for (int i = lane; i < 1024; i += 64) hist[i] = 0u;
+    {
+      const uint4 z4 = make_uint4(0u, 0u, 0u, 0u);
+#pragma unroll
+      for (int i = 0; i < 4; ++i) *(uint4*)(hist + 16 * lane + 4 * i) = z4;
+    }
     wavebar();
-    if (first && !degen) {
+    if (__builtin_expect(first && !degen, 1)) {
+#define SEL_HISTO(arr, hf)                                                     \
+      _Pragma("unroll") for (int i = 0; i < NR; ++i) {                         \
+        const int eb = 64 * ((hf) * NR + i);                                   \
+        if (eb < N) {                                         \
+          int bn = (int)((arr[i] - lo) * scale);                               \
+          bn = bn > 1023 ? 1023 : bn;                                          \
+          if (eb + 64 <= N) atomicAdd(&hist[bn], 1u);                          \
+          else if (eb + lane < N) atomicAdd(&hist[bn], 1u);                    \
+        }                                                                      \
+      }
+      if constexpr (NH == 2) {
+        SEL_LOAD(0);
+#pragma unroll
+        for (int i = 0; i < NR; ++i) {
+          const int e = 64 * (NR + i) + lane;
+          vpre[i] = (e < N) ? sc[e] : -INFINITY;
+        }
+        SEL_HISTO(v, 0)
+        SEL_HISTO(vpre, 1)
+      } else {
 #pragma unroll 1
-      for (int hf = 0; hf < NH; ++hf) {
-        if (NH > 1) SEL_LOAD(hf);
-#pragma unroll
-        for (int i = 0; i < NR; ++i) {
-          const int eb = 64 * (hf * NR + i);
-          if (eb < N) {
-            int bn = (int)((v[i] - lo) * scale);
-            bn = bn > 1023 ? 1023 : bn;
-            if (eb + 64 <= N) atomicAdd(&hist[bn], 1u);
-            else if (eb + lane < N) atomicAdd(&hist[bn], 1u);
-          }
+        for (int hf = 0; hf < NH; ++hf) {
+          if (NH > 1) SEL_LOAD(hf);
+          SEL_HISTO(v, hf)
         }
       }
+#undef SEL_HISTO
     } else {
 #pragma unroll 1
       for (int hf = 0; hf < NH; ++hf) {
@@ -1199,13 +1286,10 @@
     unsigned ssum = 0;
 #pragma unroll
     for (int i = 0; i < 16; ++i) ssum += hist[16 * lane + i];
-    unsigned x = ssum;
-#pragma unroll
-    for (int off = 1; off < 64; off <<= 1) {
-      const unsigned y = __shfl_down(x, off);
-      if (lane + off < 64) x += y;
-    }
-    const unsigned sufx = x - ssum;
+    const unsigned pre = wave_prefix_incl(ssum);
+    const unsigned tot = (unsigned)__builtin_amdgcn_readlane((int)pre, 63);
+    const unsigned sufx = tot - pre;
+    const unsigned x = sufx + ssum;
     const bool cross = (sufx < (unsigned)need) && (x >= (unsigned)need);
     int myT = 0, myAbove = 0, myC = 0;
     if (cross) {
@@ -1218,9 +1302,9 @@
     }
     const unsigned long long bal = __ballot(cross);
     const int src = bal ? (int)__builtin_ctzll(bal) : 0;
-    T = __shfl(myT, src); above = __shfl(myAbove, src);
-    const int cT = __shfl(myC, src);
-    if (cT <= SEL_CAP) { rankmode = true; break; }
+    T = __builtin_amdgcn_readlane(myT, src); above = __builtin_amdgcn_readlane(myAbove, src);
+    const int cT = __builtin_amdgcn_readlane(myC, src);
+    if (__builtin_expect(cT <= SEL_CAP, 1)) { rankmode = true; break; }
     first = false;
     need -= above;
     float nlo = INFINITY, nhi = -INFINITY;
@@ -1232,57 +1316,78 @@
         if (v[i] >= lo && v[i] <= hi && sel_bin(v[i], lo, scale, degen) == T) { nlo = fminf(nlo, v[i]); nhi = fmaxf(nhi, v[i]); }
       }
     }
-    lo = wave_min(nlo); hi = wave_max(nhi);
+    lo = __builtin_bit_cast(float, __builtin_amdgcn_readfirstlane(__builtin_bit_cast(int, wave_min(nlo))));
+    hi = __builtin_bit_cast(float, __builtin_amdgcn_readfirstlane(__builtin_bit_cast(int, wave_max(nhi))));
   }
   const int pick = rankmode ? need - above : need;
   int running = 0;
-  const unsigned long long ltmask = (lane == 0) ? 0ull : (~0ull >> (64 - lane));
   const bool fastfinal = rankmode && first && !degen;
 #pragma unroll 1
   for (int hf = 0; hf < NH; ++hf) {
-    if (NH > 1) SEL_LOAD(hf);
+    if (NH > 1) {
+      if (NH == 2 && fastfinal) {
+        if (hf == 1) {
+#pragma unroll
+          for (int i = 0; i < NR; ++i) v[i] = vpre[i];
+        }
+      } else {
+        SEL_LOAD(hf);
+      }
+    }
     int mlo = 0, mhi = 0;
-#pragma unroll
-    for (int i = 0; i < NR; ++i) {
-      const int eb = 64 * (hf * NR + i);
-      if (eb < N) {
-        const float vv = v[i];
-        unsigned long long bs, bc;
-        if (fastfinal) {
-          int bn = (int)((vv - lo) * scale);
-          bn = bn > 1023 ? 1023 : bn;
-          bs = __ballot(bn > T);
-          bc = __ballot(bn == T);
-        } else {
-          bool s = vv > hi;
-          bool c;
-          if (rankmode) {
-            const bool inr = (vv >= lo && vv <= hi);
-            const int bn = inr ? sel_bin(vv, lo, scale, degen) : -1;
-            s = s || (bn > T);
-            c = (bn == T);
-          } else {
-            c = (vv == hi);
-          }
-          bc = __ballot(c);
-          if (!rankmode) {
-            const int pos = running + __popcll(bc & ltmask);
-            s = s || (c && pos < pick);
-          }
-          bs = __ballot(s);
-        }
-        if (bc != 0ull) {
-          if (rankmode) {
-            const bool c = (bc >> lane) & 1ull;
-            const int pos = running + __popcll(bc & ltmask);
-            if (c) { candv[pos] = vv; candi[pos] = eb + lane; }
-          }
-          running += __popcll(bc);
-        }
-        if (lane == i) { mlo = (int)(unsigned)bs; mhi = (int)(unsigned)(bs >> 32); }
-      }
-      if ((i & 7) == 7) __builtin_amdgcn_sched_barrier(0);
-    }
+#define FIN_GROUP(I)                                                                                    \
+    if constexpr ((I) < NR) {                                                                           \
+      const int eb = 64 * (hf * NR + (I));                                                              \
+      if (eb < N) {                                                                    \
+        const float vv = v[(I)];                                                                        \
+        unsigned long long bs, bc;                                                                      \
+        if (__builtin_expect(fastfinal, 1)) {                                                           \
+          int bn = (int)((vv - lo) * scale);   \
+          bn = bn > 1023 ? 1023 : bn;                                                                   \
+          bs = __ballot(bn > T);                                                                        \
+          bc = __ballot(bn == T);                                                                       \
+        } else {                                                                                        \
+          bool s_ = vv > hi;                                                                            \
+          bool c_;                                                                                      \
+          if (rankmode) {                                                                               \
+            const bool inr = (vv >= lo && vv <= hi);                                                    \
+            const int bn = inr ? sel_bin(vv, lo, scale, degen) : -1;                                    \
+            s_ = s_ || (bn > T);                                                                        \
+            c_ = (bn == T);                                                                             \
+          } else {                                                                                      \
+            c_ = (vv == hi);                                                                            \
+          }                                                                                             \
+          bc = __ballot(c_);                                                                            \
+          if (!rankmode) {                                                                              \
+            const int pos = running + (int)__builtin_amdgcn_mbcnt_hi((unsigned)(bc >> 32), __builtin_amdgcn_mbcnt_lo((unsigned)bc, 0u)); \
+            s_ = s_ || (c_ && pos < pick);                                                              \
+          }                                                                                             \
+          bs = __ballot(s_);                                                                            \
+        }                                                                                               \
+        if (__builtin_expect(bc != 0ull, 0)) {                                   \
+          if (rankmode) {                                                                               \
+            const bool c_ = (bc >> lane) & 1ull;                                                        \
+            const int pos = running + (int)__builtin_amdgcn_mbcnt_hi((unsigned)(bc >> 32), __builtin_amdgcn_mbcnt_lo((unsigned)bc, 0u)); \
+            if (c_) { candv[pos] = vv; candi[pos] = eb + lane; }                                        \
+          }                                                                                             \
+          running += __popcll(bc);                                                                      \
+        }                                                                                               \
+        asm volatile("s_nop 1\n\tv_writelane_b32 %0, %2, " #I "\n\tv_writelane_b32 %1, %3, " #I         \
+                     : "+v"(mlo), "+v"(mhi)                                                            \
+                     : "s"(__builtin_amdgcn_readfirstlane((int)(unsigned)bs)),                          \
+                       "s"(__builtin_amdgcn_readfirstlane((int)(unsigned)(bs >> 32))));                 \
+      }                                                                                                 \
+    }
+    FIN_GROUP(0) FIN_GROUP(1) FIN_GROUP(2) FIN_GROUP(3) FIN_GROUP(4) FIN_GROUP(5) FIN_GROUP(6) FIN_GROUP(7)
+    __builtin_amdgcn_sched_barrier(0);
+    FIN_GROUP(8) FIN_GROUP(9) FIN_GROUP(10) FIN_GROUP(11) FIN_GROUP(12) FIN_GROUP(13) FIN_GROUP(14) FIN_GROUP(15)
+    __builtin_amdgcn_sched_barrier(0);
+    FIN_GROUP(16) FIN_GROUP(17) FIN_GROUP(18) FIN_GROUP(19) FIN_GROUP(20) FIN_GROUP(21) FIN_GROUP(22) FIN_GROUP(23)
+    __builtin_amdgcn_sched_barrier(0);
+    FIN_GROUP(24) FIN_GROUP(25) FIN_GROUP(26) FIN_GROUP(27) FIN_GROUP(28) FIN_GROUP(29) FIN_GROUP(30) FIN_GROUP(31)
+    __builtin_amdgcn_sched_barrier(0);
+    FIN_GROUP(32)
+#undef FIN_GROUP
     {
       const int wd = 2 * (hf * NR + lane);
       if (lane < NR && wd < nwords) {
@@ -1313,21 +1418,13 @@
 template <bool SAMPLE>
 DI void dsa_item(const P& p, int b, int tok0, int qpos0, int nkeys, float* sc, int scs,
                          char* smem, const int tid, unsigned* ctr, int& nxt) {
-  const int lane = tid & 63, w = tid >> 6;
+  const int lane = tid & 63, w = __builtin_amdgcn_readfirstlane(tid >> 6);
   const int r = lane & 31, hh = lane >> 5;
   const int NT = (nkeys + 63) >> 6;
   unsigned* sMask = (unsigned*)(smem + 73728);
   float* sBias = (float*)(smem + 73728 + 32 * MASK_W * 4);
-  if (tid < 256) sBias[tid] = p.rel_bias[tid] * LOG2E;
   float* sBT = sBias + 256;
-  for (int e = tid; e < 249 * 8; e += NBLK_THREADS) {
-    const int rel = (e >> 3) - 185;
-    const int n = rel < 0 ? -rel : rel;
-    int bk = n;
-    if (n >= 8) bk = 8 + (n >= 12) + (n >= 16) + (n >= 23) + (n >= 32) + (n >= 46) + (n >= 64) + (n >= 91);
-    if (rel > 0) bk += 16;
-    sBT[e] = p.rel_bias[bk * 8 + (e & 7)] * LOG2E;
-  }
+  float rmn0 = INFINITY, rmx0 = -INFINITY, rmn1 = INFINITY, rmx1 = -INFINITY;
   {
     constexpr int LS = 72;
     h16* sKI = (h16*)smem;
@@ -1343,16 +1440,16 @@
 #pragma unroll
     for (int i = 0; i < 16; ++i)
       w16[i] = p.WI[(size_t)(tok0 + 4 * w + 2 * hh + (i >> 3)) * 8 + (i & 3) + 4 * ((i >> 2) & 1)];
-    h8 sh[2];
-    float4 sf[2][2];
-#define KI_GLOAD(kt)                                                                                  \
+    h8 shA[2], shB[2];
+    float4 sfA[2][2], sfB[2][2];
+#define KI_GLOAD(kt, sh, sf)                                                                          \
   {                                                                                                   \
     _Pragma("unroll") for (int i = 0; i < 2; ++i) {                                                   \
       const int q = tid + NBLK_THREADS * i;                                                           \
       const int s = (kt) * 128 + (q >> 3), lcc = q & 7;                                               \
       if (!SAMPLE) {                                                                                  \
         sh[i] = (s < nkeys) ? *(const h8*)(p.KI + (size_t)(b * 2048 + s) * 64 + lcc * 8) : zero8();   \
-      } else if (s < PAST) {                                                                          \
+      } else if ((kt) * 128 + 127 < PAST || s < PAST) {   \
         const float* src = p.c_kidx + ((size_t)(b * PAST + s) * 64 + lcc * 8);                        \
         sf[i][0] = *(const float4*)src; sf[i][1] = *(const float4*)(src + 4);                         \
       } else if (s < SKEYS) {                                                                         \
@@ -1362,58 +1459,70 @@
       }                                                                                               \
     }                                                                                                 \
   }
-#define KI_SSTORE(kt, buf)                                                                            \
+#define KI_SSTORE(kt, buf, sh, sf)                                                                    \
   {                                                                                                   \
     _Pragma("unroll") for (int i = 0; i < 2; ++i) {                                                   \
       const int q = tid + NBLK_THREADS * i;                                                           \
       const int s = (kt) * 128 + (q >> 3), lcc = q & 7;                                               \
       h8 v;                                                                                           \
-      if (SAMPLE) v = (s < PAST) ? cvt8(sf[i][0], sf[i][1]) : __builtin_bit_cast(h8, sf[i][0]);       \
+      if (SAMPLE) v = ((kt) * 128 + 127 < PAST || s < PAST) ? cvt8(sf[i][0], sf[i][1]) : __builtin_bit_cast(h8, sf[i][0]); \
       else v = sh[i];                                                                                 \
       *(h8*)(sKI + ((buf) * 128 + (q >> 3)) * LS + lcc * 8) = v;                                      \
     }                                                                                                 \
   }
-    KI_GLOAD(0);
+#define IDX_TILE(kt, buf)                                                                             \
+  {                                                                                                   \
+    const h16* kbase = sKI + (buf) * 128 * LS + r * LS + 8 * hh;                                      \
+    _Pragma("unroll") for (int sub = 0; sub < 4; ++sub) {                                             \
+      const int key0 = (kt) * 128 + 32 * sub;                                                         \
+      if (key0 < nkeys) {                                                            \
+        f16v D;                                                                                       \
+        _Pragma("unroll") for (int i = 0; i < 16; ++i) D[i] = 0.f;                                    \
+        _Pragma("unroll") for (int t = 0; t < 4; ++t) {                                               \
+          const h8 bf = *(const h8*)(kbase + 32 * sub * LS + 16 * t);                                 \
+          D = MFMA32(ai[t], bf, D);                                                                   \
+        }                                                                                             \
+        float ps0 = 0.f, ps1 = 0.f;   \
+        _Pragma("unroll") for (int i = 0; i < 8; ++i) {                                               \
+          ps0 = fmaf(relu1(D[i]), w16[i], ps0);                                                       \
+          ps1 = fmaf(relu1(D[8 + i]), w16[8 + i], ps1);                                               \
+        }                                                                                             \
+        float* so = sc + (size_t)(4 * w + 2 * hh) * scs + key0 + r;                                   \
+        so[0] = ps0;                                                                                  \
+        so[scs] = ps1;                                                                                \
+        rmn0 = fminf(rmn0, ps0); rmx0 = fmaxf(rmx0, ps0);                                             \
+        rmn1 = fminf(rmn1, ps1); rmx1 = fmaxf(rmx1, ps1);                                             \
+      }                                                                                               \
+    }                                                                                                 \
+  }
+    KI_GLOAD(0, shA, sfA);
 #pragma unroll
     for (int t = 0; t < 4; ++t) pin8(ai[t]);
 #pragma unroll
     for (int i = 0; i < 16; ++i) pinf(w16[i]);
-    KI_SSTORE(0, 0);
+    KI_SSTORE(0, 0, shA, sfA);
+    if (NTA > 1) KI_GLOAD(1, shA, sfA);
     __syncthreads();
-    int buf = 0;
-    for (int kt = 0; kt < NTA; ++kt) {
-      if (kt + 1 < NTA) KI_GLOAD(kt + 1);
-      const h16* kbase = sKI + buf * 128 * LS + r * LS + 8 * hh;
-#pragma unroll
-      for (int sub = 0; sub < 4; ++sub) {
-        const int key0 = kt * 128 + 32 * sub;
-        if (key0 < nkeys) {
-          f16v D;
-#pragma unroll
-          for (int i = 0; i < 16; ++i) D[i] = 0.f;
-#pragma unroll
-          for (int t = 0; t < 4; ++t) {
-            const h8 bf = *(const h8*)(kbase + 32 * sub * LS + 16 * t);
-            D = MFMA32(ai[t], bf, D);
-          }
-          mfma_settle();
-          float ps0 = 0.f, ps1 = 0.f;
-#pragma unroll
-          for (int i = 0; i < 8; ++i) {
-            ps0 = fmaf(relu1(D[i]), w16[i], ps0);
-            ps1 = fmaf(relu1(D[8 + i]), w16[8 + i], ps1);
-          }
-          float* so = sc + (size_t)(4 * w + 2 * hh) * scs + key0 + r;
-          so[0] = ps0;
-          so[scs] = ps1;
-        }
-      }
-      if (kt + 1 < NTA) KI_SSTORE(kt + 1, buf ^ 1);
+    for (int kt = 0; kt < NTA; kt += 2) {
+      if (kt + 2 < NTA) KI_GLOAD(kt + 2, shB, sfB);
+      IDX_TILE(kt, 0);
+      if (kt + 1 < NTA) KI_SSTORE(kt + 1, 1, shA, sfA);
       __syncthreads();
-      buf ^= 1;
-    }
+      if (kt + 1 < NTA) {
+        if (kt + 3 < NTA) KI_GLOAD(kt + 3, shA, sfA);
+        IDX_TILE(kt + 1, 1);
+        if (kt + 2 < NTA) KI_SSTORE(kt + 2, 0, shB, sfB);
+        __syncthreads();
+      }
+    }
+#undef IDX_TILE
 #undef KI_GLOAD
 #undef KI_SSTORE
+  }
+#pragma unroll
+  for (int off = 16; off > 0; off >>= 1) {
+    rmn0 = fminf(rmn0, __shfl_xor(rmn0, off)); rmx0 = fmaxf(rmx0, __shfl_xor(rmx0, off));
+    rmn1 = fminf(rmn1, __shfl_xor(rmn1, off)); rmx1 = fmaxf(rmx1, __shfl_xor(rmx1, off));
   }
     constexpr int LS = 136;
     h16* sKb = (h16*)smem;
@@ -1439,7 +1548,7 @@
       const int s = (kt) * 64 + row;                                                                   \
       if (!SAMPLE) {                                                                                   \
         sh[i] = *(const h8*)(((cc < 16) ? p.KB : p.VB) + (size_t)(b * 2048 + s) * 128 + c16 * 8);      \
-      } else if (s < PAST) {                                                                           \
+      } else if ((kt) * 64 + 63 < PAST || s < PAST) {   \
         const float* src = ((cc < 16) ? p.c_k : p.c_v) + ((size_t)(b * PAST + s) * 128 + c16 * 8);     \
         sf[i][0] = *(const float4*)src; sf[i][1] = *(const float4*)(src + 4);                          \
       } else if (s < SKEYS) {                                                                          \
@@ -1456,7 +1565,7 @@
       const int row = q >> 5, cc = q & 31, c16 = cc & 15;                                              \
       const int s = (kt) * 64 + row;                                                                   \
       h8 v;                                                                                            \
-      if (SAMPLE) v = (s < PAST) ? cvt8(sf[i][0], sf[i][1]) : __builtin_bit_cast(h8, sf[i][0]);        \
+      if (SAMPLE) v = ((kt) * 64 + 63 < PAST || s < PAST) ? cvt8(sf[i][0], sf[i][1]) : __builtin_bit_cast(h8, sf[i][0]); \
       else v = sh[i];                                                                                  \
       *(h8*)(((cc < 16) ? sKb : sVb) + ((buf) * 64 + row) * LS + c16 * 8) = v;                         \
     }                                                                                                  \
@@ -1482,10 +1591,12 @@
 #pragma unroll 1
     for (int qw = 0; qw < 4; ++qw) {
       const int ql = 4 * w + qw;
+      const float rlo = __shfl((qw & 1) ? rmn1 : rmn0, (qw >> 1) * 32), rhi = __shfl((qw & 1) ? rmx1 : rmx0, (qw >> 1) * 32);
       wave_select<SNR, SAMPLE ? 2 : 1>(sc + (size_t)ql * scs, nkeys, sMask + ql * MASK_W, hist, candv, candi, lane, vpre,
-                                      (qw < 3) ? sc + (size_t)(ql + 1) * scs : (const float*)nullptr);
-    }
-  }
+                                      (qw < 3) ? sc + (size_t)(ql + 1) * scs : (const float*)nullptr, rlo, rhi);
+    }
+  }
+  if (SAMPLE) { DSA_QLOAD; KV_GLOAD(0); }
   __syncthreads();
   {
     const float bias_far = sBias[15 * 8 + head];
@@ -1495,7 +1606,6 @@
 #pragma unroll
       for (int i = 0; i < 16; ++i) O[dt][i] = 0.f;
     float m = -1.0e29f, l = 0.f;
-    if (SAMPLE) { DSA_QLOAD; KV_GLOAD(0); }
 #undef DSA_QLOAD
 #pragma unroll
     for (int t = 0; t < 4; ++t) pin8(qf[t]);
@@ -1513,10 +1623,12 @@
       const int nb = __float_as_int(NEGBIG);
       const int im0 = (int)~mw0, im1 = (int)~mw1;
       const float boff = nearb ? 0.f : bias_far;
-      MASKINIT16(S0, im0, nb);
-      MASKINIT16(S1, im1, nb);
+      const float mref = (m > -1.0e28f) ? m : 0.f;
+      const float cbase = boff - mref;
+      MASKINITB16(S0, im0, nb, cbase);
+      MASKINITB16(S1, im1, nb, cbase);
       asm volatile("s_nop 1");
-      if (nearb) {
+      if (__builtin_expect(nearb, 0)) {
         const float* bt = sBT + (kt * 64 + 4 * hh - pq + 185) * 8 + head;
 #pragma unroll
         for (int i = 0; i < 16; ++i) {
@@ -1550,13 +1662,20 @@
 #pragma unroll
       for (int f = 0; f < 4; ++f) DSA_VLOAD(f);
       mfma_settle();
-      float mx = max3f(S0[0], S0[1], S1[0]);
-      mx = max3f(mx, S1[1], S0[2]);
-#pragma unroll
-      for (int i = 2; i < 15; ++i) mx = max3f(mx, S1[i], S0[i + 1]);
-      mx = fmaxf(mx, S1[15]);
-      mx = xhalf_max(mx) + boff;
-      if (__any(mx > m + RESC_T)) {
+      float mx;
+      {
+        float ma = max3f(S0[0], S0[1], S0[2]), mb = max3f(S0[8], S0[9], S0[10]);
+        float mc = max3f(S1[0], S1[1], S1[2]), md = max3f(S1[8], S1[9], S1[10]);
+        ma = max3f(ma, S0[3], S0[4]); mb = max3f(mb, S0[11], S0[12]);
+        mc = max3f(mc, S1[3], S1[4]); md = max3f(md, S1[11], S1[12]);
+        ma = max3f(ma, S0[5], S0[6]); mb = max3f(mb, S0[13], S0[14]);
+        mc = max3f(mc, S1[5], S1[6]); md = max3f(md, S1[13], S1[14]);
+        ma = max3f(ma, S0[7], S0[15]); mc = max3f(mc, S1[7], S1[15]);
+        ma = max3f(ma, mb, mc);
+        mx = fmaxf(ma, md);
+      }
+      mx = xhalf_max(mx) + mref;
+      if (__builtin_expect(__any(mx > m + RESC_T), 0)) {
         const float mn = fmaxf(m, mx);
         const float alpha = fast_exp2(m - mn);
         m = mn;
@@ -1565,16 +1684,16 @@
         for (int dt = 0; dt < 2; ++dt)
 #pragma unroll
           for (int i = 0; i < 16; ++i) O[dt][i] *= alpha;
+        const float rb = mref - mn;
+#pragma unroll
+        for (int i = 0; i < 16; ++i) { S0[i] += rb; S1[i] += rb; }
       }
       {
-        const float msub = m - boff;
-        const f2v m2 = {msub, msub};
         f2v rs2 = {0.f, 0.f};
 #pragma unroll
         for (int i = 0; i < 16; i += 2) {
           f2v a = {S0[i], S0[i + 1]};
           f2v c = {S1[i], S1[i + 1]};
-          a -= m2; c -= m2;
           a[0] = fast_exp2(a[0]); a[1] = fast_exp2(a[1]);
           c[0] = fast_exp2(c[0]); c[1] = fast_exp2(c[1]);
           rs2 += a; rs2 += c;
@@ -1602,6 +1721,12 @@
     if (threadIdx.x == 0) nxt = (int)atomicAdd(ctr, 1u);
     const float inv = 1.f / (l + __shfl_xor(l, 32));
     h16* Ot = (h16*)smem + w * (8 * 264);
+    h8 gbv[4];
+#pragma unroll
+    for (int i = 0; i < 4; ++i) {
+      const int q = lane + 64 * i;
+      gbv[i] = *(const h8*)(p.GB + (size_t)(tok0 + 8 * (w & 3) + (q >> 5)) * 512 + kv * 256 + (q & 31) * 8);
+    }
     {
       const int q8 = r >> 2;
 #pragma unroll
@@ -1622,7 +1747,7 @@
       const int row = q >> 5, ch = q & 31;
       const int tk = tok0 + 8 * (w & 3) + row;
       const h8 y = *(const h8*)(Ot + row * 264 + ch * 8);
-      const h8 gb = *(const h8*)(p.GB + (size_t)tk * 512 + kv * 256 + ch * 8);
+      const h8 gb = gbv[i];
       h8 o;
 #pragma unroll
       for (int j = 0; j < 8; ++j) o[j] = (h16)((float)y[j] * (float)gb[j]);
@@ -1633,36 +1758,59 @@
 }
 
 #define ITEMS_PER_Q 136
-DI void phase2(const P& p, char* smem, int cidx = 0) {
+__constant__ unsigned char c_p2order[128] = {126, 127, 124, 125, 122, 123, 120, 121, 118, 119, 116, 117, 114, 115, 112, 113, 110, 111, 108, 109, 106, 107, 104, 105, 102, 103, 100, 101, 98, 99, 96, 97, 94, 95, 92, 93, 62, 63, 90, 91, 60, 61, 58, 59, 88, 89, 56, 57, 54, 55, 86, 87, 52, 53, 50, 51, 84, 85, 48, 49, 82, 83, 46, 47, 44, 45, 80, 81, 42, 43, 40, 41, 78, 79, 38, 39, 36, 37, 76, 77, 34, 35, 32, 33, 74, 75, 30, 31, 28, 29, 72, 73, 26, 27, 24, 25, 22, 23, 20, 21, 18, 19, 16, 17, 14, 15, 12, 13, 10, 11, 8, 9, 70, 71, 6, 7, 4, 5, 68, 69, 2, 3, 66, 67, 0, 1, 64, 65};
+DI void phase2(const P& p, char* smem, XBar& xb, int cidx = 0) {
   volatile int& s_item = *(volatile int*)(smem + SMEM_BYTES - 16);
   const int xq = blockIdx.x & 7;
   unsigned* ctr = &p.counters[cidx * 8 + xq];
   if (threadIdx.x == 0) s_item = (int)atomicAdd(ctr, 1u);
+  {
+    const int tid = threadIdx.x;
+    float* sBias = (float*)(smem + 73728 + 32 * MASK_W * 4);
+    float* sBT = sBias + 256;
+    if (tid < 256) sBias[tid] = p.rel_bias[tid] * LOG2E;
+    for (int e = tid; e < 249 * 8; e += NBLK_THREADS) {
+      const int rel = (e >> 3) - 185;
+      const int n = rel < 0 ? -rel : rel;
+      int bk = n;
+      if (n >= 8) bk = 8 + (n >= 12) + (n >= 16) + (n >= 23) + (n >= 32) + (n >= 46) + (n >= 64) + (n >= 91);
+      if (rel > 0) bk += 16;
+      sBT[e] = p.rel_bias[bk * 8 + (e & 7)] * LOG2E;
+    }
+  }
   __syncthreads();
-  int item = s_item;
+  int item = __builtin_amdgcn_readfirstlane(s_item);
+  bool synced = false;
   while (item < ITEMS_PER_Q) {
     int nxt = 0;
     const int tid = opaque_tid();
     if (item < 4) {
       const int b = xq + 8 * item;
-      mla_item<true>(p, b, NP + b * 32, SKEYS, smem, tid, ctr, nxt);
+      dsa_item<true>(p, b, NP + b * 32, PAST, SKEYS, p.scS + (size_t)b * 32 * SC_STRIDE_S, SC_STRIDE_S, smem, tid, ctr, nxt);
     } else if (item < 8) {
       const int b = xq + 8 * (item - 4);
-      dsa_item<true>(p, b, NP + b * 32, PAST, SKEYS, p.scS + (size_t)b * 32 * SC_STRIDE_S, SC_STRIDE_S, smem, tid, ctr, nxt);
+      if (!synced) { xcd_wait(xb, 3u); synced = true; }
+      mla_item<true>(p, b, NP + b * 32, SKEYS, smem, tid, ctr, nxt);
     } else {
       const int k = item - 8;
-      const int kind = k & 1, sub = (k >> 1) & 1, b = xq, c = 31 - (k >> 2);
+      const int code = c_p2order[k];
+      const int kind = code >> 6, sub = code & 1, b = xq, c = (code >> 1) & 31;
       const int tok0 = b * 2048 + c * 64 + sub * 32;
       const int nkeys = 64 * (c + 1);
-      if (kind == 0) mla_item<false>(p, b, tok0, nkeys, smem, tid, ctr, nxt);
-      else dsa_item<false>(p, b, tok0, c * 64 + sub * 32, nkeys, p.scP + (size_t)blockIdx.x * 32 * SC_STRIDE_P,
-                           SC_STRIDE_P, smem, tid, ctr, nxt);
+      if (kind == 0) {
+        if (!synced) { xcd_wait(xb, 3u); synced = true; }
+        mla_item<false>(p, b, tok0, nkeys, smem, tid, ctr, nxt);
+      } else {
+        dsa_item<false>(p, b, tok0, c * 64 + sub * 32, nkeys, p.scP + (size_t)blockIdx.x * 32 * SC_STRIDE_P,
+                        SC_STRIDE_P, smem, tid, ctr, nxt);
+      }
     }
     if (threadIdx.x == 0) s_item = nxt;
     __syncthreads();
-    item = s_item;
+    item = __builtin_amdgcn_readfirstlane(s_item);
     __syncthreads();
   }
+  if (!synced) xcd_wait(xb, 3u);
 }
 
 template <int BM>
@@ -1788,11 +1936,25 @@
   phase0(p, smem);
   xcd_barrier(xb, 1u, smem);
   phase1(p, smem);
-  xcd_barrier(xb, 2u, smem);
+  xcd_arrive(xb, 2u);
+  h8 pf2 = zero8();
+  if (gridDim.x >= 64 && blockIdx.x >= 32) {
+    const int pn = (int)((blockIdx.x - 32) % 5);
+    pf2 = *(const h8*)(p.Wq + (size_t)(pn * 256 + (threadIdx.x >> 1)) * 256 + (threadIdx.x & 1) * 64);
+  }
+  xcd_wait(xb, 2u);
+  pin8(pf2);
   phase1b(p, smem);
-  xcd_barrier(xb, 3u, smem);
-  phase2(p, smem);
-  xcd_barrier(xb, 4u, smem);
+  xcd_arrive(xb, 3u);
+  phase2(p, smem, xb);
+  xcd_arrive(xb, 4u);
+  h8 pf4 = zero8();
+  if (blockIdx.x < 256) {
+    const int pn = (int)((blockIdx.x >> 3) & 3);
+    pf4 = *(const h8*)(p.Wt_out + (size_t)(pn * 256 + (threadIdx.x >> 1)) * 1024 + (threadIdx.x & 1) * 64);
+  }
+  xcd_wait(xb, 4u);
+  pin8(pf4);
   phase3(p, smem);
   xcd_barrier(xb, 5u, smem);
   phase4(p);
```

Result: faster. 537.5 us (-12.9%).
